# Optimization experiments

Hardware: AMD Instinct MI355X
Metric: run time of the kernel (lower is better)

Reference implementation:

```python
"""One inference step of a hybrid autoregressive decoder trunk (Hymba-style parallel head groups).

Per layer (pre-RMSNorm, plain residual adds):
  x += W_out [ SSD(Mamba-2) head group | multi-scale pooling head group ]( RMSNorm(x) W_in )
  x += MemoryCrossAttention(RMSNorm(x); K/V of 256 memory tokens, 4 heads)
  x += ConvGatedMLP(RMSNorm(x))   (depthwise causal width-3 conv between up-projection and SiLU gate)
then one final RMSNorm.

Inputs (D = D_MODEL, H = 16 SSD heads, P = 64, N = 128, D_XBC = 1536, D_POOL = 1024, D_FF = 2816):
  x_prompt (BATCH, SEQ, D), x_sample (DEC_BATCH, DEC_SEQ, D), mem_prompt (BATCH, 256, D)
  state_ssm      (DEPTH, DEC_BATCH, H, P, N)       SSD recurrent state
  state_ssm_conv (DEPTH, DEC_BATCH, 3, D_XBC)      last 3 pre-conv x/B/C rows
  state_pool     (DEPTH, DEC_BATCH, 15, D_POOL)    last 15 pooling-input rows
  state_ffn_conv (DEPTH, DEC_BATCH, 2, 2*D_FF)     last 2 up-projected rows
  cache_mem_k, cache_mem_v (DEPTH, DEC_BATCH, 256, 4, 256)  memory keys / values
  followed by the weights (leading DEPTH axis) and final_norm (D,).

Returns the tuple
  (y_prompt (BATCH,SEQ,D), y_sample (DEC_BATCH,DEC_SEQ,D),
   ssm_prompt (DEPTH,BATCH,H,P,N), ssm_sample (DEPTH,DEC_BATCH,H,P,N),
   conv_prompt (DEPTH,BATCH,3,D_XBC), conv_sample (DEPTH,DEC_BATCH,3,D_XBC),
   pool_prompt (DEPTH,BATCH,15,D_POOL), pool_sample (DEPTH,DEC_BATCH,15,D_POOL),
   ffn_prompt (DEPTH,BATCH,2,2*D_FF), ffn_sample (DEPTH,DEC_BATCH,2,2*D_FF),
   mem_k_prompt (DEPTH,BATCH,256,4,256), mem_v_prompt (DEPTH,BATCH,256,4,256)).
"""
import math
import jax, jax.numpy as jnp
from jax import lax


D_MODEL = 1024
BATCH = 8
SEQ = 2048
DEPTH = 1
DEC_BATCH = 128
DEC_SEQ = 4
PAST_LEN = 16384

D_SSM = D_MODEL
SSM_HEAD_DIM = 64
SSM_HEADS = D_SSM // SSM_HEAD_DIM
SSM_GROUPS = 2
SSM_STATE = 128
SSM_CONV = 4
SSM_CHUNK = 128
D_XBC = D_SSM + 2 * SSM_GROUPS * SSM_STATE
D_POOL = D_MODEL
POOL_WINDOWS = (2, 4, 8, 16)
POOL_GROUPS = len(POOL_WINDOWS)
POOL_GROUP_DIM = D_POOL // POOL_GROUPS
POOL_HIST = max(POOL_WINDOWS) - 1
D_MIX = D_SSM + D_POOL
D_IN_PROJ = D_SSM + D_XBC + SSM_HEADS + D_POOL
N_MEM = 256
MEM_HEADS = 4
MEM_HEAD_DIM = D_MODEL // MEM_HEADS
D_FF = 2816
FFN_CONV = 3
EPS = 1e-6


def rmsnorm(x, g):
    xf = x.astype(jnp.float32)
    y = xf * lax.rsqrt(jnp.mean(xf * xf, axis=-1, keepdims=True) + EPS)
    return (y * g.astype(jnp.float32)).astype(x.dtype)


def gated_group_rmsnorm(y, z, g):
    shp = y.shape
    t = (y * jax.nn.silu(z)).astype(jnp.float32).reshape(shp[:-1] + (SSM_GROUPS, shp[-1] // SSM_GROUPS))
    t = t * lax.rsqrt(jnp.mean(t * t, axis=-1, keepdims=True) + EPS)
    return (t.reshape(shp) * g.astype(jnp.float32)).astype(y.dtype)


def causal_dwconv(prev, x, w, b):
    width = w.shape[0]
    seqlen = x.shape[1]
    ext = jnp.concatenate([prev, x], axis=1)
    y = b + sum(ext[:, k:k + seqlen] * w[k] for k in range(width))
    return y, ext[:, ext.shape[1] - (width - 1):]


def ssd_chunked(x, dt, a, b_in, c_in, h0):
    '''Exact per-token causal SSD recurrence h_t = exp(dt_t a) h_{t-1} + dt_t x_t B_t^T, y_t = h_t C_t,
    evaluated in chunked (dual) form. x (B,L,H,P), dt (B,L,H), a (H,), b_in/c_in (B,L,G,N), h0 (B,H,P,N).'''
    bsz, seqlen, n_heads, hd = x.shape
    n_groups, n_state = b_in.shape[2], b_in.shape[3]
    rep = n_heads // n_groups
    q = min(SSM_CHUNK, seqlen)
    nc = -(-seqlen // q)
    pad = nc * q - seqlen
    f32 = jnp.float32

    def chunked(t):
        t = jnp.pad(t.astype(f32), [(0, 0), (0, pad)] + [(0, 0)] * (t.ndim - 2))
        return t.reshape((bsz, nc, q) + t.shape[2:])

    xdt = chunked(x * dt[..., None]).reshape(bsz, nc, q, n_groups, rep, hd)
    da = chunked(dt * a).reshape(bsz, nc, q, n_groups, rep)
    bc = chunked(b_in)
    cc = chunked(c_in)
    acs = jnp.cumsum(da, axis=2)
    seg = acs[:, :, :, None] - acs[:, :, None, :]
    causal = jnp.tril(jnp.ones((q, q), dtype=bool))[None, None, :, :, None, None]
    decay = jnp.where(causal, jnp.exp(jnp.where(causal, seg, 0.0)), 0.0)
    cb = jnp.einsum('bclgn,bcsgn->bclsg', cc, bc)
    y_diag = jnp.einsum('bclsg,bclsgr,bcsgrp->bclgrp', cb, decay, xdt)
    decay_end = jnp.exp(acs[:, :, -1:] - acs)
    chunk_states = jnp.einsum('bcsgn,bcsgr,bcsgrp->bcgrpn', bc, decay_end, xdt)
    chunk_decay = jnp.exp(acs[:, :, -1])

    def step(h, inp):
        s, dcy = inp
        return h * dcy[..., None, None] + s, h

    h_init = h0.astype(f32).reshape(bsz, n_groups, rep, hd, n_state)
    h_final, h_prev = lax.scan(step, h_init, (jnp.moveaxis(chunk_states, 1, 0), jnp.moveaxis(chunk_decay, 1, 0)))
    h_prev = jnp.moveaxis(h_prev, 0, 1)
    y_off = jnp.einsum('bclgn,bcgrpn,bclgr->bclgrp', cc, h_prev, jnp.exp(acs))
    y = (y_diag + y_off).reshape(bsz, nc * q, n_heads, hd)[:, :seqlen]
    return y.astype(x.dtype), h_final.reshape(bsz, n_heads, hd, n_state).astype(h0.dtype)


def multiscale_pool(prev, v, start):
    '''Trailing-window means (windows 2/4/8/16 on four channel groups) minus the token, cumulative-sum form.
    prev (B, POOL_HIST, D_POOL) earlier rows, v (B, L, D_POOL), start = absolute position of v[:, 0].'''
    seqlen = v.shape[1]
    ext = jnp.concatenate([prev, v], axis=1)
    cs = jnp.pad(jnp.cumsum(ext.astype(jnp.float32), axis=1), [(0, 0), (1, 0), (0, 0)])
    pos = start + jnp.arange(seqlen)
    e = POOL_HIST + 1
    outs = []
    for gi, w in enumerate(POOL_WINDOWS):
        lo, hi = gi * POOL_GROUP_DIM, (gi + 1) * POOL_GROUP_DIM
        win = cs[:, e:e + seqlen, lo:hi] - cs[:, e - w:e - w + seqlen, lo:hi]
        cnt = jnp.minimum(pos + 1, w).astype(jnp.float32)[None, :, None]
        outs.append(win / cnt)
    pooled = jnp.concatenate(outs, axis=-1) - v.astype(jnp.float32)
    return pooled.astype(v.dtype), ext[:, ext.shape[1] - POOL_HIST:]


def memory_kv(mem, norm_memkv, w_mk, w_mv):
    bsz = mem.shape[0]
    hm = rmsnorm(mem, norm_memkv)
    k = (hm @ w_mk).reshape(bsz, N_MEM, MEM_HEADS, MEM_HEAD_DIM)
    v = (hm @ w_mv).reshape(bsz, N_MEM, MEM_HEADS, MEM_HEAD_DIM)
    return k, v


def hybrid_layer(x, mem_k, mem_v, ssm_h, conv_buf, pool_buf, ffn_buf, start,
                 norm_mix, w_in, ssm_conv_w, ssm_conv_b, ssm_dt_bias, ssm_a_log, ssm_d, ssm_norm,
                 w_pool, pool_scale, w_out, norm_mem, w_mq, w_mo,
                 norm_ffn, w_up, ffn_conv_w, ffn_conv_b, w_down):
    bsz, seqlen, _ = x.shape
    f32 = jnp.float32
    h = rmsnorm(x, norm_mix)
    proj = h @ w_in
    z, xbc, dt_raw, v_pool = jnp.split(proj, [D_SSM, D_SSM + D_XBC, D_SSM + D_XBC + SSM_HEADS], axis=-1)
    xbc, conv_new = causal_dwconv(conv_buf, xbc, ssm_conv_w, ssm_conv_b)
    xbc = jax.nn.silu(xbc)
    xs, b_ssm, c_ssm = jnp.split(xbc, [D_SSM, D_SSM + SSM_GROUPS * SSM_STATE], axis=-1)
    xs = xs.reshape(bsz, seqlen, SSM_HEADS, SSM_HEAD_DIM)
    dt = jax.nn.softplus((dt_raw + ssm_dt_bias).astype(f32))
    a = -jnp.exp(ssm_a_log.astype(f32))
    y, ssm_new = ssd_chunked(xs, dt, a,
                             b_ssm.reshape(bsz, seqlen, SSM_GROUPS, SSM_STATE),
                             c_ssm.reshape(bsz, seqlen, SSM_GROUPS, SSM_STATE), ssm_h)
    y = y + xs * ssm_d[:, None]
    y = gated_group_rmsnorm(y.reshape(bsz, seqlen, D_SSM), z, ssm_norm)
    pooled, pool_new = multiscale_pool(pool_buf, v_pool, start)
    pooled = jnp.einsum('blgc,gcd->blgd', pooled.reshape(bsz, seqlen, POOL_GROUPS, POOL_GROUP_DIM), w_pool)
    pooled = pooled.reshape(bsz, seqlen, D_POOL) * pool_scale
    x = x + jnp.concatenate([y, pooled], axis=-1) @ w_out
    h = rmsnorm(x, norm_mem)
    qm = (h @ w_mq).reshape(bsz, seqlen, MEM_HEADS, MEM_HEAD_DIM)
    s = jnp.einsum('blhd,bmhd->bhlm', qm, mem_k).astype(f32) * (MEM_HEAD_DIM ** -0.5)
    pr = jax.nn.softmax(s, axis=-1).astype(x.dtype)
    o = jnp.einsum('bhlm,bmhd->blhd', pr, mem_v).reshape(bsz, seqlen, D_MODEL)
    x = x + o @ w_mo
    h = rmsnorm(x, norm_ffn)
    u = h @ w_up
    u, ffn_new = causal_dwconv(ffn_buf, u, ffn_conv_w, ffn_conv_b)
    g, val = jnp.split(u, [D_FF], axis=-1)
    x = x + (jax.nn.silu(g) * val) @ w_down
    return x, ssm_new, conv_new, pool_new, ffn_new


def setup_inputs(seed: int = 0) -> dict:
    key = jax.random.key(seed)
    ks = iter(jax.random.split(key, 48))
    f32 = jnp.float32

    def nrm(shape, scale):
        return jax.random.normal(next(ks), shape, f32) * scale

    def gain(shape):
        return 1.0 + nrm(shape, 0.02)

    dt0 = jnp.exp(jax.random.uniform(next(ks), (DEPTH, SSM_HEADS), f32)
                  * (math.log(0.1) - math.log(0.001)) + math.log(0.001))
    dt_bias = dt0 + jnp.log(-jnp.expm1(-dt0))
    a_log = jnp.log(jax.random.uniform(next(ks), (DEPTH, SSM_HEADS), f32, 1.0, 16.0))
    return {
        'x_prompt': nrm((BATCH, SEQ, D_MODEL), 1.0),
        'x_sample': nrm((DEC_BATCH, DEC_SEQ, D_MODEL), 1.0),
        'mem_prompt': nrm((BATCH, N_MEM, D_MODEL), 1.0),
        'state_ssm': nrm((DEPTH, DEC_BATCH, SSM_HEADS, SSM_HEAD_DIM, SSM_STATE), 0.1),
        'state_ssm_conv': nrm((DEPTH, DEC_BATCH, SSM_CONV - 1, D_XBC), 1.0),
        'state_pool': nrm((DEPTH, DEC_BATCH, POOL_HIST, D_POOL), 1.0),
        'state_ffn_conv': nrm((DEPTH, DEC_BATCH, FFN_CONV - 1, 2 * D_FF), 1.0),
        'cache_mem_k': nrm((DEPTH, DEC_BATCH, N_MEM, MEM_HEADS, MEM_HEAD_DIM), 1.0),
        'cache_mem_v': nrm((DEPTH, DEC_BATCH, N_MEM, MEM_HEADS, MEM_HEAD_DIM), 1.0),
        'norm_mix': gain((DEPTH, D_MODEL)),
        'w_in': nrm((DEPTH, D_MODEL, D_IN_PROJ), D_MODEL ** -0.5),
        'ssm_conv_w': nrm((DEPTH, SSM_CONV, D_XBC), 0.5),
        'ssm_conv_b': nrm((DEPTH, D_XBC), 0.02),
        'ssm_dt_bias': dt_bias,
        'ssm_a_log': a_log,
        'ssm_d': 1.0 + nrm((DEPTH, SSM_HEADS), 0.1),
        'ssm_norm': gain((DEPTH, D_SSM)),
        'w_pool': nrm((DEPTH, POOL_GROUPS, POOL_GROUP_DIM, POOL_GROUP_DIM), POOL_GROUP_DIM ** -0.5),
        'pool_scale': 1.0 + nrm((DEPTH, D_POOL), 0.1),
        'w_out': nrm((DEPTH, D_MIX, D_MODEL), D_MIX ** -0.5),
        'norm_mem': gain((DEPTH, D_MODEL)),
        'norm_memkv': gain((DEPTH, D_MODEL)),
        'w_mq': nrm((DEPTH, D_MODEL, D_MODEL), D_MODEL ** -0.5),
        'w_mk': nrm((DEPTH, D_MODEL, D_MODEL), D_MODEL ** -0.5),
        'w_mv': nrm((DEPTH, D_MODEL, D_MODEL), D_MODEL ** -0.5),
        'w_mo': nrm((DEPTH, D_MODEL, D_MODEL), D_MODEL ** -0.5),
        'norm_ffn': gain((DEPTH, D_MODEL)),
        'w_up': nrm((DEPTH, D_MODEL, 2 * D_FF), D_MODEL ** -0.5),
        'ffn_conv_w': nrm((DEPTH, FFN_CONV, 2 * D_FF), 0.5),
        'ffn_conv_b': nrm((DEPTH, 2 * D_FF), 0.02),
        'w_down': nrm((DEPTH, D_FF, D_MODEL), D_FF ** -0.5),
        'final_norm': gain((D_MODEL,)),
    }


def reference(x_prompt, x_sample, mem_prompt, state_ssm, state_ssm_conv, state_pool, state_ffn_conv,
              cache_mem_k, cache_mem_v,
              norm_mix, w_in, ssm_conv_w, ssm_conv_b, ssm_dt_bias, ssm_a_log, ssm_d, ssm_norm,
              w_pool, pool_scale, w_out, norm_mem, norm_memkv, w_mq, w_mk, w_mv, w_mo,
              norm_ffn, w_up, ffn_conv_w, ffn_conv_b, w_down, final_norm):
    layer_params = [norm_mix, w_in, ssm_conv_w, ssm_conv_b, ssm_dt_bias, ssm_a_log, ssm_d, ssm_norm,
                    w_pool, pool_scale, w_out, norm_mem, w_mq, w_mo,
                    norm_ffn, w_up, ffn_conv_w, ffn_conv_b, w_down]
    dtp = x_prompt.dtype
    hp, hs = x_prompt, x_sample
    ssm_p, ssm_s, conv_p, conv_s, pool_p, pool_s, ffn_p, ffn_s, mk_p, mv_p = ([] for _ in range(10))
    for i in range(DEPTH):
        lp = [p[i] for p in layer_params]
        mem_k, mem_v = memory_kv(mem_prompt, norm_memkv[i], w_mk[i], w_mv[i])
        hp, s1, s2, s3, s4 = hybrid_layer(
            hp, mem_k, mem_v,
            jnp.zeros((BATCH, SSM_HEADS, SSM_HEAD_DIM, SSM_STATE), dtp),
            jnp.zeros((BATCH, SSM_CONV - 1, D_XBC), dtp),
            jnp.zeros((BATCH, POOL_HIST, D_POOL), dtp),
            jnp.zeros((BATCH, FFN_CONV - 1, 2 * D_FF), dtp),
            0, *lp)
        ssm_p.append(s1); conv_p.append(s2); pool_p.append(s3); ffn_p.append(s4)
        mk_p.append(mem_k); mv_p.append(mem_v)
        hs, t1, t2, t3, t4 = hybrid_layer(
            hs, cache_mem_k[i], cache_mem_v[i], state_ssm[i], state_ssm_conv[i], state_pool[i],
            state_ffn_conv[i], PAST_LEN, *lp)
        ssm_s.append(t1); conv_s.append(t2); pool_s.append(t3); ffn_s.append(t4)
    y_prompt = rmsnorm(hp, final_norm)
    y_sample = rmsnorm(hs, final_norm)
    return (y_prompt, y_sample,
            jnp.stack(ssm_p), jnp.stack(ssm_s),
            jnp.stack(conv_p), jnp.stack(conv_s),
            jnp.stack(pool_p), jnp.stack(pool_s),
            jnp.stack(ffn_p), jnp.stack(ffn_s),
            jnp.stack(mk_p), jnp.stack(mv_p))
```

## Files before the change

### kernel.hip

```cpp
#include <hip/hip_runtime.h>
#include <hip/hip_cooperative_groups.h>
#include <cstdio>
namespace cg = cooperative_groups;

typedef unsigned short bf16_t;
typedef short bf16x8 __attribute__((ext_vector_type(8)));
typedef short s16x4 __attribute__((ext_vector_type(4)));
typedef float f32x4 __attribute__((ext_vector_type(4)));
typedef unsigned u32x4 __attribute__((ext_vector_type(4)));
typedef unsigned u32x2 __attribute__((ext_vector_type(2)));
#define LDSB __attribute__((address_space(3)))

constexpr int TP = 16384, TS = 512, TT = TP + TS;
constexpr int NTHR = 512;
constexpr int LDS_BYTES = 139264 + 256;
constexpr float EPS = 1e-6f;
#ifndef PHASE_MASK
#define PHASE_MASK 0xFFFF
#endif
#ifndef REPEAT_MASK
#define REPEAT_MASK 0
#endif
#ifndef PROBE3
#define PROBE3 0
#endif
#ifndef EXTRA_SYNCS
#define EXTRA_SYNCS 0
#endif

constexpr size_t O_YP = 0;
constexpr size_t O_YS = O_YP + (size_t)TP * 1024;
constexpr size_t O_SSMP = O_YS + (size_t)TS * 1024;
constexpr size_t O_SSMS = O_SSMP + (size_t)8 * 16 * 64 * 128;
constexpr size_t O_CONVP = O_SSMS + (size_t)128 * 16 * 64 * 128;
constexpr size_t O_CONVS = O_CONVP + (size_t)8 * 3 * 1536;
constexpr size_t O_POOLP = O_CONVS + (size_t)128 * 3 * 1536;
constexpr size_t O_POOLS = O_POOLP + (size_t)8 * 15 * 1024;
constexpr size_t O_FFNP = O_POOLS + (size_t)128 * 15 * 1024;
constexpr size_t O_FFNS = O_FFNP + (size_t)8 * 2 * 5632;
constexpr size_t O_MK = O_FFNS + (size_t)128 * 2 * 5632;
constexpr size_t O_MV = O_MK + (size_t)8 * 256 * 1024;

constexpr size_t W_WIN = 0;
constexpr size_t W_WPOOL = W_WIN + (size_t)3584 * 1024 * 2;
constexpr size_t W_WOUT = W_WPOOL + (size_t)4 * 256 * 256 * 2;
constexpr size_t W_WMQ = W_WOUT + (size_t)1024 * 2048 * 2;
constexpr size_t W_WMK = W_WMQ + (size_t)1024 * 1024 * 2;
constexpr size_t W_WMV = W_WMK + (size_t)1024 * 1024 * 2;
constexpr size_t W_WMO = W_WMV + (size_t)1024 * 1024 * 2;
constexpr size_t W_WUP = W_WMO + (size_t)1024 * 1024 * 2;
constexpr size_t W_WDOWN = W_WUP + (size_t)5632 * 1024 * 2;
constexpr size_t W_H = W_WDOWN + (size_t)1024 * 2816 * 2;
constexpr size_t W_HM = W_H + (size_t)TT * 1024 * 2;
constexpr size_t W_KB = W_HM + (size_t)2048 * 1024 * 2;
constexpr size_t W_VT = W_KB + (size_t)2048 * 1024 * 2;
constexpr size_t W_DT = W_VT + (size_t)2048 * 1024 * 2;
constexpr size_t W_XRES = W_DT + (size_t)TT * 16 * 4;
constexpr size_t W_ARENA = W_XRES + (size_t)TT * 1024 * 4;
constexpr size_t W_Z = W_ARENA;
constexpr size_t W_PROJ2 = W_Z + (size_t)TT * 1024 * 2;
constexpr size_t W_XACT = W_PROJ2 + (size_t)TT * 2560 * 2;
constexpr size_t W_POOLED = W_XACT + (size_t)TT * 1536 * 2;
constexpr size_t W_Y = W_POOLED + (size_t)TT * 1024 * 2;
constexpr size_t W_MIX = W_Y + (size_t)TT * 1024 * 2;
constexpr size_t W_END_A = W_MIX + (size_t)TT * 2048 * 2;
constexpr size_t W_Q = W_PROJ2;
constexpr size_t W_P = W_Q + (size_t)TT * 1024 * 2;
constexpr size_t W_O = W_P + (size_t)TP * 1024 * 2;
constexpr size_t W_U = W_ARENA;
constexpr size_t W_ACT = W_U + (size_t)TT * 5632 * 2;
constexpr size_t W_END_C = W_ACT + (size_t)TT * 2816 * 2;
constexpr size_t W_BAR = W_END_A;
constexpr size_t W_SS1 = W_BAR + 16384;
constexpr size_t W_SS2 = W_SS1 + (size_t)TT * 4;
constexpr size_t W_TOTAL = W_SS2 + (size_t)TT * 4;
static_assert(W_O + (size_t)TT * 1024 * 2 <= W_POOLED, "era B overflow");
static_assert(W_END_C <= W_END_A, "era C overflow");

struct Params {
    const float *x_prompt, *x_sample, *mem_prompt, *state_ssm, *state_conv, *state_pool, *state_ffn, *cache_k, *cache_v;
    const float *norm_mix, *w_in, *conv_w, *conv_b, *dt_bias, *a_log, *ssm_d, *ssm_norm, *w_pool, *pool_scale, *w_out;
    const float *norm_mem, *norm_memkv, *w_mq, *w_mk, *w_mv, *w_mo, *norm_ffn, *w_up, *ffn_w, *ffn_b, *w_down, *final_norm;
    float* out;
    char* ws;
    int ph_lo, ph_hi;
};

typedef const __attribute__((address_space(4))) Params* PP;

__device__ __forceinline__ unsigned pk2(float lo, float hi) { unsigned r; asm("v_cvt_pk_bf16_f32 %0, %1, %2" : "=v"(r) : "v"(lo), "v"(hi)); return r; }
__device__ __forceinline__ bf16_t f2bf(float f) { return (bf16_t)(pk2(f, 0.f) & 0xffffu); }
__device__ __forceinline__ float bf2f(bf16_t b) { return __uint_as_float(((unsigned)b) << 16); }
__device__ __forceinline__ float bflo(unsigned u) { return __uint_as_float(u << 16); }
__device__ __forceinline__ float bfhi(unsigned u) { return __uint_as_float(u & 0xffff0000u); }
__device__ __forceinline__ void unpack8(u32x4 v, float (&f)[8]) {
    f[0] = bflo(v.x); f[1] = bfhi(v.x); f[2] = bflo(v.y); f[3] = bfhi(v.y); f[4] = bflo(v.z); f[5] = bfhi(v.z); f[6] = bflo(v.w); f[7] = bfhi(v.w);
}
__device__ __forceinline__ u32x4 pack8(const float (&f)[8]) { u32x4 r; r.x = pk2(f[0], f[1]); r.y = pk2(f[2], f[3]); r.z = pk2(f[4], f[5]); r.w = pk2(f[6], f[7]); return r; }
__device__ __forceinline__ float wave_sum(float v) {
#pragma unroll
    for (int o = 1; o < 64; o <<= 1) v += __shfl_xor(v, o);
    return v;
}
__device__ __forceinline__ float wave_max(float v) {
#pragma unroll
    for (int o = 1; o < 64; o <<= 1) v = fmaxf(v, __shfl_xor(v, o));
    return v;
}
__device__ __forceinline__ float silu_f(float x) { return x / (1.0f + __expf(-x)); }

constexpr int HTB = 128 * 64 * 2;
__device__ __forceinline__ int lds_byte(int r, int c) { const int st = (r >> 4) * 2 + (c >> 5), rr = r & 15, cc = c & 31, ob = rr * 64 + cc * 2; return st * 1024 + (ob ^ (((ob >> 9) & 1) << 5)); }
__device__ __forceinline__ void stage_rc(int b, int& R, int& C) { const int st = b / 1024, sb = b % 1024, swz = sb ^ (((sb >> 9) & 1) << 5); R = (st >> 1) * 16 + swz / 64; C = (st & 1) * 32 + (swz % 64) / 2; }

enum { E_PROJ = 0, E_MEMKV, E_POOL, E_OUT, E_Q, E_QK, E_PV, E_MO, E_UP, E_DOWN };

template <int EK>
__device__ __forceinline__ float epi_apply(PP P, int row, int col, f32x4 v) {
    char* ws = P->ws;
    if constexpr (EK == E_PROJ) {
        u32x2 o; o.x = pk2(v[0], v[1]); o.y = pk2(v[2], v[3]);
        if (col < 1024) *(u32x2*)((bf16_t*)(ws + W_Z) + (size_t)row * 1024 + col) = o;
        else *(u32x2*)((bf16_t*)(ws + W_PROJ2) + (size_t)row * 2560 + (col - 1024)) = o;
    } else if constexpr (EK == E_MEMKV) {
        if (col < 1024) {
            *(f32x4*)(P->out + O_MK + (size_t)row * 1024 + col) = v;
            u32x2 o; o.x = pk2(v[0], v[1]); o.y = pk2(v[2], v[3]);
            *(u32x2*)((bf16_t*)(ws + W_KB) + (size_t)row * 1024 + col) = o;
        } else {
            const int c = col - 1024;
            *(f32x4*)(P->out + O_MV + (size_t)row * 1024 + c) = v;
            const int b = row >> 8, m = row & 255, hh = c >> 8, d = c & 255;
            bf16_t* vt = (bf16_t*)(ws + W_VT) + ((size_t)(b * 4 + hh) * 256 + d) * 256 + m;
#pragma unroll
            for (int j = 0; j < 4; ++j) vt[j * 256] = f2bf(v[j]);
        }
    } else if constexpr (EK == E_POOL) {
        const f32x4 sc = *(const f32x4*)(P->pool_scale + col);
        u32x2 o; o.x = pk2(v[0] * sc[0], v[1] * sc[1]); o.y = pk2(v[2] * sc[2], v[3] * sc[3]);
        *(u32x2*)((bf16_t*)(ws + W_MIX) + (size_t)row * 2048 + 1024 + col) = o;
    } else if constexpr (EK == E_OUT) {
        const float* xin = row < TP ? P->x_prompt + (size_t)row * 1024 : P->x_sample + (size_t)(row - TP) * 1024;
        const f32x4 x = *(const f32x4*)(xin + col) + v;
        *(f32x4*)((float*)(ws + W_XRES) + (size_t)row * 1024 + col) = x;
        u32x2 o; o.x = pk2(x[0], x[1]); o.y = pk2(x[2], x[3]);
        *(u32x2*)((bf16_t*)(ws + W_H) + (size_t)row * 1024 + col) = o;
        return (x[0] * x[0] + x[1] * x[1]) + (x[2] * x[2] + x[3] * x[3]);
    } else if constexpr (EK == E_Q) {
        u32x2 o; o.x = pk2(v[0], v[1]); o.y = pk2(v[2], v[3]);
        *(u32x2*)((bf16_t*)(ws + W_Q) + (size_t)row * 1024 + col) = o;
    } else if constexpr (EK == E_PV) {
        u32x2 o; o.x = pk2(v[0], v[1]); o.y = pk2(v[2], v[3]);
        *(u32x2*)((bf16_t*)(ws + W_O) + (size_t)row * 1024 + col) = o;
    } else if constexpr (EK == E_MO) {
        float* xr = (float*)(ws + W_XRES) + (size_t)row * 1024 + col;
        const f32x4 x = *(const f32x4*)xr + v;
        *(f32x4*)xr = x;
        u32x2 o; o.x = pk2(x[0], x[1]); o.y = pk2(x[2], x[3]);
        *(u32x2*)((bf16_t*)(ws + W_H) + (size_t)row * 1024 + col) = o;
        return (x[0] * x[0] + x[1] * x[1]) + (x[2] * x[2] + x[3] * x[3]);
    } else if constexpr (EK == E_DOWN) {
        float* xr = (float*)(ws + W_XRES) + (size_t)row * 1024 + col;
        *(f32x4*)xr = *(const f32x4*)xr + v;
    } else if constexpr (EK == E_UP) {
        u32x2 o; o.x = pk2(v[0], v[1]); o.y = pk2(v[2], v[3]);
        *(u32x2*)((bf16_t*)(ws + W_U) + (size_t)row * 5632 + col) = o;
    }
    return 0.f;
}
template <int EK>
__device__ __forceinline__ float epi_rowscale(PP P, int row) {
    if constexpr (EK == E_Q) return rsqrtf(((const float*)(P->ws + W_SS1))[row] * (1.0f / 1024.0f) + EPS) * 0.0625f;
    else if constexpr (EK == E_UP) return rsqrtf(((const float*)(P->ws + W_SS2))[row] * (1.0f / 1024.0f) + EPS);
    else return 1.0f;
}
__device__ __forceinline__ float epi_apply_rt(PP P, int ekind, int row, int col, f32x4 v) {
    switch (ekind) {
    case E_POOL: return epi_apply<E_POOL>(P, row, col, v);
    case E_OUT: return epi_apply<E_OUT>(P, row, col, v);
    case E_Q: return epi_apply<E_Q>(P, row, col, v * epi_rowscale<E_Q>(P, row));
    case E_MO: return epi_apply<E_MO>(P, row, col, v);
    default: return epi_apply<E_DOWN>(P, row, col, v);
    }
}
template <int EK>
__device__ __forceinline__ void epi_loop(PP P, const f32x4 (&acc)[2][2][4][2], int rbase, int cbase, int fq) {
#pragma unroll
    for (int ai = 0; ai < 2; ++ai)
#pragma unroll
        for (int m = 0; m < 4; ++m) {
            const int row = rbase + ai * 128 + m * 16;
            const float rs = epi_rowscale<EK>(P, row);
            float ss = 0.f;
#pragma unroll
            for (int bj = 0; bj < 2; ++bj)
#pragma unroll
                for (int n = 0; n < 2; ++n) {
                    if constexpr (EK == E_Q || EK == E_UP) ss += epi_apply<EK>(P, row, cbase + bj * 128 + n * 16, acc[ai][bj][m][n] * rs);
                    else ss += epi_apply<EK>(P, row, cbase + bj * 128 + n * 16, acc[ai][bj][m][n]);
                }
            if constexpr (EK == E_OUT || EK == E_MO) {
                ss += __shfl_xor(ss, 16); ss += __shfl_xor(ss, 32);
                if (fq == 0) unsafeAtomicAdd((float*)(P->ws + (EK == E_OUT ? W_SS1 : W_SS2)) + row, ss);
            }
        }
}

struct PhaseCfg { const char* A; const char* B; int lda, ldb, K, nbig, nsmall, ncol64, ekind; };
__device__ __forceinline__ PhaseCfg phase_cfg(PP P, int gp) {
    const char* ws = P->ws; PhaseCfg c;
    switch (gp) {
    case 1:  c.A = ws + W_H;      c.B = ws + W_WIN;   c.lda = 1024; c.ldb = 1024; c.K = 1024; c.nbig = 66 * 14 + 64; c.nsmall = 0; c.ncol64 = 56; c.ekind = E_PROJ; break;
    case 3:  c.A = ws + W_POOLED; c.B = ws + W_WPOOL; c.lda = 1024; c.ldb = 256;  c.K = 256;  c.nbig = 256; c.nsmall = 256; c.ncol64 = 16; c.ekind = E_POOL; break;
    case 5:  c.A = ws + W_MIX;    c.B = ws + W_WOUT;  c.lda = 2048; c.ldb = 2048; c.K = 2048; c.nbig = 256; c.nsmall = 256; c.ncol64 = 16; c.ekind = E_OUT; break;
    case 7:  c.A = ws + W_H;      c.B = ws + W_WMQ;   c.lda = 1024; c.ldb = 1024; c.K = 1024; c.nbig = 256; c.nsmall = 256; c.ncol64 = 16; c.ekind = E_Q; break;
    case 8:  c.A = ws + W_Q;      c.B = ws + W_KB;    c.lda = 1024; c.ldb = 1024; c.K = 256;  c.nbig = 256; c.nsmall = 0;   c.ncol64 = 16; c.ekind = E_QK; break;
    case 9:  c.A = ws + W_P;      c.B = ws + W_VT;    c.lda = 1024; c.ldb = 256;  c.K = 256;  c.nbig = 256; c.nsmall = 0;   c.ncol64 = 16; c.ekind = E_PV; break;
    case 10: c.A = ws + W_O;      c.B = ws + W_WMO;   c.lda = 1024; c.ldb = 1024; c.K = 1024; c.nbig = 256; c.nsmall = 256; c.ncol64 = 16; c.ekind = E_MO; break;
    case 12: c.A = ws + W_H;      c.B = ws + W_WUP;   c.lda = 1024; c.ldb = 1024; c.K = 1024; c.nbig = 66 * 22; c.nsmall = 0; c.ncol64 = 88; c.ekind = E_UP; break;
    default: c.A = ws + W_ACT;    c.B = ws + W_WDOWN; c.lda = 2816; c.ldb = 2816; c.K = 2816; c.nbig = 256; c.nsmall = 256; c.ncol64 = 16; c.ekind = E_DOWN; break;
    }
    return c;
}
struct UnitD { const char* A; const char* B; int row0, col0, ekind; };
__device__ __forceinline__ void map_unit(int L, int nM, int nN, int& pm, int& pn) {
    const int nwg = nM * nN, q = nwg >> 3, r = nwg & 7, xcd = L & 7, off = L >> 3;
    const int wgid = (xcd < r ? xcd * (q + 1) : r * (q + 1) + (xcd - r) * q) + off;
    const int nig = 8 * nN, gid = wgid / nig, fm = gid * 8, gsz = (nM - fm) < 8 ? (nM - fm) : 8;
    const int w = wgid - gid * nig;
    pm = fm + w % gsz; pn = w / gsz;
}
__device__ __forceinline__ UnitD unit_decode(PP P, const PhaseCfg& c, int gp, int L) {
    UnitD d; d.ekind = c.ekind;
    int pm, pn;
    switch (gp) {
    case 1:
        if (L < 924) { map_unit(L, 66, 14, pm, pn); d.A = c.A + (size_t)pm * 256 * 2048; d.B = c.B + (size_t)pn * 256 * 2048; }
        else { map_unit(L - 924, 8, 8, pm, pn); d.A = P->ws + W_HM + (size_t)pm * 256 * 2048; d.B = P->ws + W_WMK + (size_t)pn * 256 * 2048; d.ekind = E_MEMKV; }
        break;
    case 3: map_unit(L, 64, 4, pm, pn); d.A = c.A + (size_t)pm * 256 * 2048 + pn * 512; d.B = c.B + (size_t)pn * 131072; break;
    case 8: map_unit(L, 64, 4, pm, pn); d.A = c.A + (size_t)pm * 256 * 2048 + pn * 512; d.B = c.B + (size_t)(pm >> 3) * 256 * 2048 + pn * 512; break;
    case 9: map_unit(L, 64, 4, pm, pn); d.A = c.A + (size_t)pm * 256 * 2048 + pn * 512; d.B = c.B + (size_t)((pm >> 3) * 4 + pn) * 131072; break;
    case 12: map_unit(L, 66, 22, pm, pn); d.A = c.A + (size_t)pm * 256 * 2048; d.B = c.B + (size_t)pn * 256 * 2048; break;
    default: map_unit(L, 64, 4, pm, pn); d.A = c.A + (size_t)pm * 256 * c.lda * 2; d.B = c.B + (size_t)pn * 256 * c.ldb * 2; break;
    }
    d.row0 = pm * 256; d.col0 = pn * 256;
    return d;
}

__device__ __forceinline__ void gemm_phase(PP P, int gp, char* shm_g, int lb, int blk, int nblk, const int tid) {
    LDSB unsigned char* lds = (LDSB unsigned char*)shm_g;
    const int wid = __builtin_amdgcn_readfirstlane(tid >> 6), lane = tid & 63, wr = wid >> 2, wc = wid & 3, fr = lane & 15, fq = lane >> 4;
    const PhaseCfg cfg = phase_cfg(P, gp);
    const int K = cfg.K, nt = K / 64;
    unsigned voffA, voffB;
    { int R, C; stage_rc(tid * 16, R, C); voffA = (unsigned)(R * cfg.lda + C) * 2u; voffB = (unsigned)(R * cfg.ldb + C) * 2u; }
    const size_t qstepvoffA = (size_t)64 * cfg.lda * 2, qstepvoffB = (size_t)64 * cfg.ldb * 2;
    const size_t kstep = 128;
    const size_t hstepA = (size_t)128 * cfg.lda * 2, hstepB = (size_t)128 * cfg.ldb * 2;
    const unsigned ldsw = (unsigned)wid * 1024u;
    const int aoff = lds_byte(wr * 64 + fr, fq * 8), boff = lds_byte(wc * 32 + fr, fq * 8);
    const bool chain = (cfg.ekind != E_QK);
#define G_SA(b, h) (((b) * 2 + (h)) * HTB)
#define G_SB(b, h) ((4 + (b) * 2 + (h)) * HTB)
#define G_STAGE(bufoff, gbase, voff) do { \
        __builtin_amdgcn_global_load_lds((const unsigned*)((const char*)(gbase) + (voff)), (LDSB unsigned*)(lds + (bufoff) + ldsw), 16, 0, 0); \
        __builtin_amdgcn_global_load_lds((const unsigned*)((const char*)(gbase) + qstep##voff + (voff)), (LDSB unsigned*)(lds + (bufoff) + ldsw + 8192), 16, 0, 0); } while (0)
#define G_LDA(dst, b, h) do { _Pragma("unroll") for (int m = 0; m < 4; ++m) _Pragma("unroll") for (int k = 0; k < 2; ++k) dst[m][k] = *(const LDSB bf16x8*)(lds + G_SA(b, h) + aoff + m * 2048 + k * 1024); } while (0)
#define G_LDB(dst, b, h) do { _Pragma("unroll") for (int n = 0; n < 2; ++n) _Pragma("unroll") for (int k = 0; k < 2; ++k) dst[n][k] = *(const LDSB bf16x8*)(lds + G_SB(b, h) + boff + n * 2048 + k * 1024); } while (0)
#define G_MMA(ai, bj, Af, Bf) do { __builtin_amdgcn_s_setprio(1); _Pragma("unroll") for (int m = 0; m < 4; ++m) _Pragma("unroll") for (int n = 0; n < 2; ++n) _Pragma("unroll") for (int k = 0; k < 2; ++k) \
        acc[ai][bj][m][n] = __builtin_amdgcn_mfma_f32_16x16x32_bf16(Bf[n][k], Af[m][k], acc[ai][bj][m][n], 0, 0, 0); __builtin_amdgcn_s_setprio(0); } while (0)
#define G_WAIT_V(n) asm volatile("s_waitcnt vmcnt(" #n ")" ::: "memory")
#define G_WAIT_L(n) asm volatile("s_waitcnt lgkmcnt(" #n ")" ::: "memory")
#define G_BAR __builtin_amdgcn_s_barrier()
#define G_SCHED __builtin_amdgcn_sched_barrier(0)
    int u = blk;
    while (u < cfg.nbig) {
        UnitD cur = unit_decode(P, cfg, gp, u);
        f32x4 acc[2][2][4][2];
#pragma unroll
        for (int a = 0; a < 2; ++a)
#pragma unroll
            for (int b = 0; b < 2; ++b)
#pragma unroll
                for (int m = 0; m < 4; ++m)
#pragma unroll
                    for (int n = 0; n < 2; ++n) acc[a][b][m][n] = (f32x4){0.f, 0.f, 0.f, 0.f};
        bf16x8 At[4][2], B0[2][2], B1[2][2];
        const char* cA = cur.A; const char* cB = cur.B;
        G_STAGE(G_SB(0, 0), cB, voffB); G_STAGE(G_SA(0, 0), cA, voffA); G_STAGE(G_SB(0, 1), cB + hstepB, voffB); G_STAGE(G_SA(0, 1), cA + hstepA, voffA);
        if (wr == 1) G_BAR;
        G_WAIT_V(4); G_BAR;
        G_STAGE(G_SB(1, 0), cB + kstep, voffB); G_STAGE(G_SA(1, 0), cA + kstep, voffA); G_STAGE(G_SB(1, 1), cB + hstepB + kstep, voffB);
        G_WAIT_V(6); G_BAR;
        for (;;) {
            const bool has_next = chain && (u + nblk < cfg.nbig);
            UnitD nxt = cur;
            if (has_next) nxt = unit_decode(P, cfg, gp, u + nblk);
            const char* nA = nxt.A; const char* nB = nxt.B;
            for (int t = 0; t < nt; t += 2) {
                const bool last = (t == nt - 2);
                const char* a1 = cA + (size_t)(t + 1) * kstep;
                const char* a2 = last ? nA : cA + (size_t)(t + 2) * kstep; const char* b2 = last ? nB : cB + (size_t)(t + 2) * kstep;
                const char* a3 = a2 + kstep; const char* b3 = b2 + kstep;
                G_LDB(B0, 0, 0); G_SCHED; G_LDA(At, 0, 0); G_STAGE(G_SA(1, 1), a1 + hstepA, voffA);
                G_WAIT_L(8); G_BAR; G_WAIT_L(0); G_MMA(0, 0, At, B0); G_BAR; G_SCHED;
                G_LDB(B1, 0, 1); G_STAGE(G_SB(0, 0), b2, voffB);
                G_BAR; G_WAIT_L(0); G_MMA(0, 1, At, B1); G_BAR;
                G_LDA(At, 0, 1); G_STAGE(G_SA(0, 0), a2, voffA);
                G_BAR; G_WAIT_L(0); G_MMA(1, 0, At, B0); G_BAR; G_SCHED;
                G_STAGE(G_SB(0, 1), b2 + hstepB, voffB);
                G_WAIT_V(6); G_BAR; G_MMA(1, 1, At, B1); G_BAR;
                G_LDB(B0, 1, 0); G_SCHED; G_LDA(At, 1, 0); G_STAGE(G_SA(0, 1), a2 + hstepA, voffA);
                G_WAIT_L(8); G_BAR; G_WAIT_L(0); G_MMA(0, 0, At, B0); G_BAR; G_SCHED;
                G_LDB(B1, 1, 1); G_STAGE(G_SB(1, 0), b3, voffB);
                G_BAR; G_WAIT_L(0); G_MMA(0, 1, At, B1); G_BAR;
                G_LDA(At, 1, 1); G_STAGE(G_SA(1, 0), a3, voffA);
                G_BAR; G_WAIT_L(0); G_MMA(1, 0, At, B0); G_BAR; G_SCHED;
                G_STAGE(G_SB(1, 1), b3 + hstepB, voffB);
                G_WAIT_V(6); G_BAR; G_MMA(1, 1, At, B1); G_BAR;
            }
            if (chain) {
                const int rbase = cur.row0 + wr * 64 + fr, cbase = cur.col0 + wc * 32 + fq * 4;
                switch (cur.ekind) {
                case E_PROJ: epi_loop<E_PROJ>(P, acc, rbase, cbase, fq); break;
                case E_MEMKV: epi_loop<E_MEMKV>(P, acc, rbase, cbase, fq); break;
                case E_POOL: epi_loop<E_POOL>(P, acc, rbase, cbase, fq); break;
                case E_OUT: epi_loop<E_OUT>(P, acc, rbase, cbase, fq); break;
                case E_Q: epi_loop<E_Q>(P, acc, rbase, cbase, fq); break;
                case E_PV: epi_loop<E_PV>(P, acc, rbase, cbase, fq); break;
                case E_MO: epi_loop<E_MO>(P, acc, rbase, cbase, fq); break;
                case E_UP: epi_loop<E_UP>(P, acc, rbase, cbase, fq); break;
                default: epi_loop<E_DOWN>(P, acc, rbase, cbase, fq); break;
                }
            }
            if (!has_next) break;
#pragma unroll
            for (int a = 0; a < 2; ++a)
#pragma unroll
                for (int b = 0; b < 2; ++b)
#pragma unroll
                    for (int m = 0; m < 4; ++m)
#pragma unroll
                        for (int n = 0; n < 2; ++n) acc[a][b][m][n] = (f32x4){0.f, 0.f, 0.f, 0.f};
            cur = nxt; cA = nA; cB = nB; u += nblk;
        }
        G_WAIT_V(0);
        if (wr == 0) G_BAR;
        G_BAR;
        if (!chain) {
            float* redm = (float*)(shm_g + 131072);
            float* reds = (float*)(shm_g + 135168);
#pragma unroll
            for (int ai = 0; ai < 2; ++ai)
#pragma unroll
                for (int m = 0; m < 4; ++m) {
                    float t = -3.0e38f;
#pragma unroll
                    for (int bj = 0; bj < 2; ++bj)
#pragma unroll
                        for (int n = 0; n < 2; ++n)
#pragma unroll
                            for (int j = 0; j < 4; ++j) t = fmaxf(t, acc[ai][bj][m][n][j]);
                    t = fmaxf(t, __shfl_xor(t, 16)); t = fmaxf(t, __shfl_xor(t, 32));
                    if (fq == 0) redm[(ai * 128 + wr * 64 + m * 16 + fr) * 4 + wc] = t;
                }
            __syncthreads();
#pragma unroll
            for (int ai = 0; ai < 2; ++ai)
#pragma unroll
                for (int m = 0; m < 4; ++m) {
                    const f32x4 r = *(const f32x4*)(redm + (ai * 128 + wr * 64 + m * 16 + fr) * 4);
                    const float M = fmaxf(fmaxf(r[0], r[1]), fmaxf(r[2], r[3]));
                    float s = 0.f;
#pragma unroll
                    for (int bj = 0; bj < 2; ++bj)
#pragma unroll
                        for (int n = 0; n < 2; ++n)
#pragma unroll
                            for (int j = 0; j < 4; ++j) { const float e = __expf(acc[ai][bj][m][n][j] - M); acc[ai][bj][m][n][j] = e; s += e; }
                    s += __shfl_xor(s, 16); s += __shfl_xor(s, 32);
                    if (fq == 0) reds[(ai * 128 + wr * 64 + m * 16 + fr) * 4 + wc] = s;
                }
            __syncthreads();
#pragma unroll
            for (int ai = 0; ai < 2; ++ai)
#pragma unroll
                for (int m = 0; m < 4; ++m) {
                    const int rl = ai * 128 + wr * 64 + m * 16 + fr;
                    const f32x4 r = *(const f32x4*)(reds + rl * 4);
                    const float inv = 1.0f / ((r[0] + r[1]) + (r[2] + r[3]));
                    bf16_t* prow = (bf16_t*)(P->ws + W_P) + (size_t)(cur.row0 + rl) * 1024 + cur.col0;
#pragma unroll
                    for (int bj = 0; bj < 2; ++bj)
#pragma unroll
                        for (int n = 0; n < 2; ++n) {
                            const f32x4 v = acc[ai][bj][m][n];
                            u32x2 o; o.x = pk2(v[0] * inv, v[1] * inv); o.y = pk2(v[2] * inv, v[3] * inv);
                            *(u32x2*)(prow + bj * 128 + wc * 32 + n * 16 + fq * 4) = o;
                        }
                }
            __syncthreads();
        }
        u += nblk;
    }
#undef G_SA
#undef G_SB
#undef G_STAGE
#undef G_LDA
#undef G_LDB
#undef G_MMA
    const int rot = cfg.nbig % nblk;
    for (int s0 = (lb - rot + nblk) % nblk; s0 < cfg.nsmall; s0 += nblk) {
        const int pr = s0 / cfg.ncol64, pc = s0 % cfg.ncol64;
        const int row0 = TP + pr * 32, col0 = pc * 64;
        const bf16_t* Ab = (const bf16_t*)cfg.A + (size_t)row0 * cfg.lda;
        const bf16_t* Bb;
        if (gp == 3) { const int g = pc >> 2; Ab += g * 256; Bb = (const bf16_t*)cfg.B + (size_t)g * 65536 + (size_t)(col0 - g * 256) * 256; }
        else Bb = (const bf16_t*)cfg.B + (size_t)col0 * cfg.ldb;
        const int kw = K >> 3, nks = kw >> 5;
        f32x4 acc[2][4];
#pragma unroll
        for (int mi = 0; mi < 2; ++mi)
#pragma unroll
            for (int ni = 0; ni < 4; ++ni) acc[mi][ni] = (f32x4){0.f, 0.f, 0.f, 0.f};
        const bf16_t* ap = Ab + (size_t)fr * cfg.lda + wid * kw + fq * 8;
        const bf16_t* bp = Bb + (size_t)fr * cfg.ldb + wid * kw + fq * 8;
        for (int ks = 0; ks < nks; ++ks) {
            bf16x8 a[2], b[4];
#pragma unroll
            for (int mi = 0; mi < 2; ++mi) a[mi] = *(const bf16x8*)(ap + (size_t)mi * 16 * cfg.lda + ks * 32);
#pragma unroll
            for (int ni = 0; ni < 4; ++ni) b[ni] = *(const bf16x8*)(bp + (size_t)ni * 16 * cfg.ldb + ks * 32);
#pragma unroll
            for (int mi = 0; mi < 2; ++mi)
#pragma unroll
                for (int ni = 0; ni < 4; ++ni) acc[mi][ni] = __builtin_amdgcn_mfma_f32_16x16x32_bf16(b[ni], a[mi], acc[mi][ni], 0, 0, 0);
        }
        float* red = (float*)shm_g;
#pragma unroll
        for (int mi = 0; mi < 2; ++mi)
#pragma unroll
            for (int ni = 0; ni < 4; ++ni) *(f32x4*)(red + wid * 2048 + (mi * 16 + fr) * 64 + ni * 16 + fq * 4) = acc[mi][ni];
        __syncthreads();
        {
            const int r = tid >> 4, c = (tid & 15) * 4;
            f32x4 v = *(const f32x4*)(red + r * 64 + c);
#pragma unroll
            for (int w = 1; w < 8; ++w) v += *(const f32x4*)(red + w * 2048 + r * 64 + c);
            float ss = epi_apply_rt(P, cfg.ekind, row0 + r, col0 + c, v);
            if (cfg.ekind == E_OUT || cfg.ekind == E_MO) {
                ss += __shfl_xor(ss, 1); ss += __shfl_xor(ss, 2); ss += __shfl_xor(ss, 4); ss += __shfl_xor(ss, 8);
                if ((tid & 15) == 0) unsafeAtomicAdd((float*)(P->ws + (cfg.ekind == E_OUT ? W_SS1 : W_SS2)) + row0 + r, ss);
            }
        }
        __syncthreads();
    }
}

__device__ __forceinline__ void tr_tile(const float* __restrict__ src, int ld_src, bf16_t* __restrict__ dst, int ld_dst, int k0, int n0s, int n0d, float* tile, const int tid, const float* __restrict__ gain = nullptr) {
    { const int kr = tid >> 4, nc = (tid & 15) * 4;
#pragma unroll
      for (int i = 0; i < 2; ++i) { const int k = kr + i * 32; f32x4 v = *(const f32x4*)(src + (size_t)(k0 + k) * ld_src + n0s + nc); if (gain) v *= gain[k0 + k];
          tile[k * 65 + nc + 0] = v[0]; tile[k * 65 + nc + 1] = v[1]; tile[k * 65 + nc + 2] = v[2]; tile[k * 65 + nc + 3] = v[3]; } }
    __syncthreads();
    { const int n = tid >> 3, k8 = (tid & 7) * 8; float f[8];
#pragma unroll
      for (int e = 0; e < 8; ++e) f[e] = tile[(k8 + e) * 65 + n];
      *(u32x4*)(dst + (size_t)(n0d + n) * ld_dst + k0 + k8) = pack8(f); }
    __syncthreads();
}

__device__ __forceinline__ void phase_prep(PP P, char* shm, int blk, int nblk, const int tid) {
    const int wid = tid >> 6, lane = tid & 63;
    float* tile = (float*)shm;
    float* wdt = (float*)(shm + 32768);
    for (int i = blk * NTHR + tid; i < 2 * TT; i += nblk * NTHR) ((float*)(P->ws + W_SS1))[i] = 0.f;
    for (int i = tid; i < 1024 * 16; i += NTHR) { const int k = i >> 4, hd = i & 15; wdt[hd * 1024 + k] = P->w_in[(size_t)k * 3600 + 2560 + hd]; }
    __syncthreads();
    char* ws = P->ws;
    for (int it = blk; it < TT / 8 + 2048 / 8; it += nblk) {
        const bool ismem = it >= TT / 8;
        const int row = (ismem ? it - TT / 8 : it) * 8 + wid;
        const float* xr = ismem ? P->mem_prompt + (size_t)row * 1024 : (row < TP ? P->x_prompt + (size_t)row * 1024 : P->x_sample + (size_t)(row - TP) * 1024);
        const float* gg = ismem ? P->norm_memkv : P->norm_mix;
        bf16_t* orow = (bf16_t*)(ws + (ismem ? W_HM : W_H)) + (size_t)row * 1024;
        f32x4 xv[4]; float ss = 0.f;
#pragma unroll
        for (int j = 0; j < 4; ++j) { xv[j] = *(const f32x4*)(xr + j * 256 + lane * 4); ss += xv[j][0] * xv[j][0] + xv[j][1] * xv[j][1] + xv[j][2] * xv[j][2] + xv[j][3] * xv[j][3]; }
        ss = wave_sum(ss);
        const float rstd = rsqrtf(ss * (1.0f / 1024.0f) + EPS);
#pragma unroll
        for (int j = 0; j < 4; ++j) { const f32x4 g4 = *(const f32x4*)(gg + j * 256 + lane * 4); xv[j] = xv[j] * rstd * g4;
            u32x2 o; o.x = pk2(xv[j][0], xv[j][1]); o.y = pk2(xv[j][2], xv[j][3]); *(u32x2*)(orow + j * 256 + lane * 4) = o; }
        if (!ismem) {
            float mine = 0.f;
#pragma unroll
            for (int hd = 0; hd < 16; ++hd) {
                float acc = 0.f;
#pragma unroll
                for (int j = 0; j < 4; ++j) { const f32x4 w4 = *(const f32x4*)(wdt + hd * 1024 + j * 256 + lane * 4); acc += xv[j][0] * w4[0] + xv[j][1] * w4[1] + xv[j][2] * w4[2] + xv[j][3] * w4[3]; }
                acc = wave_sum(acc);
                if (lane == hd) mine = acc;
            }
            if (lane < 16) { const float x = mine + P->dt_bias[lane]; const float ey = __expf(-fabsf(x)); const float l1p = ey < 0.03f ? ey * (1.0f - ey * (0.5f - ey * (0.33333333f - 0.25f * ey))) : __logf(1.0f + ey); const float sp = fmaxf(x, 0.f) + l1p; ((float*)(ws + W_DT))[(size_t)row * 16 + lane] = sp; }
        }
    }
    __syncthreads();
    for (int it = blk; it < 4608; it += nblk) {
        int i = it;
        if (i < 896) { const int kt = i / 56, ntl = i % 56; const int n0d = ntl * 64; const int n0s = n0d < 2560 ? n0d : n0d + 16; tr_tile(P->w_in, 3600, (bf16_t*)(ws + W_WIN), 1024, kt * 64, n0s, n0d, tile, tid); continue; }
        i -= 896;
        if (i < 64) { const int g = i >> 4, kt = (i >> 2) & 3, ntl = i & 3; tr_tile(P->w_pool + (size_t)g * 65536, 256, (bf16_t*)(ws + W_WPOOL) + (size_t)g * 65536, 256, kt * 64, ntl * 64, ntl * 64, tile, tid); continue; }
        i -= 64;
        if (i < 512) { const int kt = i >> 4, ntl = i & 15; tr_tile(P->w_out, 1024, (bf16_t*)(ws + W_WOUT), 2048, kt * 64, ntl * 64, ntl * 64, tile, tid); continue; }
        i -= 512;
        if (i < 1024) { const int wsel = i >> 8, r = i & 255, kt = r >> 4, ntl = r & 15;
            const float* src = wsel == 0 ? P->w_mq : wsel == 1 ? P->w_mk : wsel == 2 ? P->w_mv : P->w_mo;
            bf16_t* dst = (bf16_t*)(ws + (wsel == 0 ? W_WMQ : wsel == 1 ? W_WMK : wsel == 2 ? W_WMV : W_WMO));
            tr_tile(src, 1024, dst, 1024, kt * 64, ntl * 64, ntl * 64, tile, tid, wsel == 0 ? P->norm_mem : nullptr); continue; }
        i -= 1024;
        if (i < 1408) { const int kt = i / 88, ntl = i % 88; tr_tile(P->w_up, 5632, (bf16_t*)(ws + W_WUP), 1024, kt * 64, ntl * 64, ntl * 64, tile, tid, P->norm_ffn); continue; }
        i -= 1408;
        { const int kt = i >> 4, ntl = i & 15; tr_tile(P->w_down, 1024, (bf16_t*)(ws + W_WDOWN), 2816, kt * 64, ntl * 64, ntl * 64, tile, tid); }
    }
}

__device__ __forceinline__ u32x4 ld8(const bf16_t* p) { return *(const u32x4*)p; }

__device__ __forceinline__ void phase_convpool(PP P, int gtid, int nthreads) {
    char* ws = P->ws;
    const bf16_t* proj2 = (const bf16_t*)(ws + W_PROJ2);
    bf16_t* xact = (bf16_t*)(ws + W_XACT);
    bf16_t* pooled = (bf16_t*)(ws + W_POOLED);
    for (int idx = gtid; idx < 1152 * 320; idx += nthreads) {
        const int run = idx / 320, cg = idx % 320;
        const bool samp = run >= 1024;
        int t0, len, bidx, tl0;
        if (!samp) { t0 = run * 16; len = 16; bidx = t0 >> 11; tl0 = t0 & 2047; } else { bidx = run - 1024; t0 = TP + bidx * 4; len = 4; tl0 = 0; }
        if (cg < 192) {
            const int c0 = cg * 8;
            float w0[8], w1[8], w2[8], w3[8], bs[8], h0[8], h1[8], h2[8];
#pragma unroll
            for (int e = 0; e < 8; ++e) { w0[e] = P->conv_w[c0 + e]; w1[e] = P->conv_w[1536 + c0 + e]; w2[e] = P->conv_w[3072 + c0 + e]; w3[e] = P->conv_w[4608 + c0 + e]; bs[e] = P->conv_b[c0 + e]; }
            if (samp) {
#pragma unroll
                for (int e = 0; e < 8; ++e) { h0[e] = P->state_conv[(size_t)(bidx * 3 + 0) * 1536 + c0 + e]; h1[e] = P->state_conv[(size_t)(bidx * 3 + 1) * 1536 + c0 + e]; h2[e] = P->state_conv[(size_t)(bidx * 3 + 2) * 1536 + c0 + e]; }
            } else if (tl0 > 0) {
                unpack8(ld8(proj2 + (size_t)(t0 - 3) * 2560 + c0), h0); unpack8(ld8(proj2 + (size_t)(t0 - 2) * 2560 + c0), h1); unpack8(ld8(proj2 + (size_t)(t0 - 1) * 2560 + c0), h2);
            } else {
#pragma unroll
                for (int e = 0; e < 8; ++e) { h0[e] = 0.f; h1[e] = 0.f; h2[e] = 0.f; }
            }
#pragma unroll 4
            for (int j = 0; j < len; ++j) {
                float x3[8], y[8]; unpack8(ld8(proj2 + (size_t)(t0 + j) * 2560 + c0), x3);
#pragma unroll
                for (int e = 0; e < 8; ++e) { const float v = bs[e] + w0[e] * h0[e] + w1[e] * h1[e] + w2[e] * h2[e] + w3[e] * x3[e]; y[e] = silu_f(v); }
                *(u32x4*)(xact + (size_t)(t0 + j) * 1536 + c0) = pack8(y);
                if (samp) { if (j >= 1) { float* o = P->out + O_CONVS + (size_t)(bidx * 3 + j - 1) * 1536 + c0;
#pragma unroll
                        for (int e = 0; e < 8; ++e) o[e] = x3[e]; } }
                else { const int tl = tl0 + j; if (tl >= 2045) { float* o = P->out + O_CONVP + (size_t)(bidx * 3 + tl - 2045) * 1536 + c0;
#pragma unroll
                        for (int e = 0; e < 8; ++e) o[e] = x3[e]; } }
#pragma unroll
                for (int e = 0; e < 8; ++e) { h0[e] = h1[e]; h1[e] = h2[e]; h2[e] = x3[e]; }
            }
        } else {
            const int c0 = (cg - 192) * 8; const int win = 2 << (c0 >> 8);
            const bf16_t* vp = proj2 + 1536 + c0;
            const float* prev = P->state_pool + (size_t)bidx * 15 * 1024 + c0;
            float sum[8];
#pragma unroll
            for (int e = 0; e < 8; ++e) sum[e] = 0.f;
            if (samp) {
                for (int jj = 1; jj < win; ++jj) {
#pragma unroll
                    for (int e = 0; e < 8; ++e) sum[e] += prev[(size_t)(15 - jj) * 1024 + e]; }
                float* o = P->out + O_POOLS + (size_t)bidx * 15 * 1024 + c0;
                for (int i = 0; i < 11; ++i) {
#pragma unroll
                    for (int e = 0; e < 8; ++e) o[(size_t)i * 1024 + e] = prev[(size_t)(i + 4) * 1024 + e]; }
            } else if (tl0 > 0) {
                for (int jj = 1; jj < win; ++jj) { float v[8]; unpack8(ld8(vp + (size_t)(t0 - jj) * 2560), v);
#pragma unroll
                    for (int e = 0; e < 8; ++e) sum[e] += v[e]; }
            }
            for (int j = 0; j < len; ++j) {
                float v[8], o8[8]; unpack8(ld8(vp + (size_t)(t0 + j) * 2560), v);
                const int tl = tl0 + j;
                const float inv = 1.0f / (float)(samp ? win : (tl + 1 < win ? tl + 1 : win));
#pragma unroll
                for (int e = 0; e < 8; ++e) { sum[e] += v[e]; o8[e] = sum[e] * inv - v[e]; }
                *(u32x4*)(pooled + (size_t)(t0 + j) * 1024 + c0) = pack8(o8);
                const int to = j - win + 1;
                if (samp) {
                    if (to >= 0) { float q[8]; unpack8(ld8(vp + (size_t)(t0 + to) * 2560), q);
#pragma unroll
                        for (int e = 0; e < 8; ++e) sum[e] -= q[e]; }
                    else {
#pragma unroll
                        for (int e = 0; e < 8; ++e) sum[e] -= prev[(size_t)(15 + to) * 1024 + e]; }
                    float* o = P->out + O_POOLS + (size_t)(bidx * 15 + 11 + j) * 1024 + c0;
#pragma unroll
                    for (int e = 0; e < 8; ++e) o[e] = v[e];
                } else {
                    if (tl0 + to >= 0) { float q[8]; unpack8(ld8(vp + (size_t)(t0 + to) * 2560), q);
#pragma unroll
                        for (int e = 0; e < 8; ++e) sum[e] -= q[e]; }
                    if (tl >= 2033) { float* o = P->out + O_POOLP + (size_t)(bidx * 15 + tl - 2033) * 1024 + c0;
#pragma unroll
                        for (int e = 0; e < 8; ++e) o[e] = v[e]; }
                }
            }
        }
    }
}

constexpr int CS_STR = 136;
constexpr int X_STR = 40;
__device__ __forceinline__ s16x4 tr_read(const bf16_t* p) { return __builtin_bit_cast(s16x4, __builtin_amdgcn_ds_read_tr16_b64_v4i16((LDSB s16x4*)p)); }

#define LDS_BARRIER() asm volatile("s_waitcnt lgkmcnt(0)\n\ts_barrier" ::: "memory")
__device__ __forceinline__ void ssd_prompt(PP P, int item, char* shm, const int tid) {
    const int w = tid >> 6, lane = tid & 63, fr = lane & 15, fq = lane >> 4;
    const int b = item >> 5, hd = (item >> 1) & 15, ph = item & 1, g = hd >> 3;
    const float a = -expf(P->a_log[hd]);
    const float Dh = P->ssm_d[hd];
    char* ws = P->ws;
    const bf16_t* xact = (const bf16_t*)(ws + W_XACT);
    const float* dtb = (const float*)(ws + W_DT);
    bf16_t* ybuf = (bf16_t*)(ws + W_Y);
    bf16_t* Cs = (bf16_t*)(shm);
    bf16_t* Bs = (bf16_t*)(shm + 34816);
    bf16_t* Gs = (bf16_t*)(shm + 69632);
    bf16_t* Xd = (bf16_t*)(shm + 104448);
    bf16_t* X2 = (bf16_t*)(shm + 104448 + 10240);
    bf16_t* Hs = (bf16_t*)(shm + 124928);
    float* acs = (float*)(shm + 133632);
    float* dts = (float*)(shm + 134144);
    f32x4 Hacc[2];
    Hacc[0] = (f32x4){0.f, 0.f, 0.f, 0.f}; Hacc[1] = (f32x4){0.f, 0.f, 0.f, 0.f};
    const int q4 = fr >> 2, p4 = fr & 3;
    u32x4 pc[4], pb[4], px; float pd0, pd1;
    const int ls = tid >> 4, ln8 = (tid & 15) * 8;
    const int xs = tid >> 2, xp8 = (tid & 3) * 8;
#define SSD_PREFETCH(cc) do { const int _t0 = b * 2048 + (cc) * 128; \
        _Pragma("unroll") for (int i = 0; i < 4; ++i) { const bf16_t* src = xact + (size_t)(_t0 + ls + i * 32) * 1536 + g * 128 + ln8; pc[i] = *(const u32x4*)(src + 1280); pb[i] = *(const u32x4*)(src + 1024); } \
        px = *(const u32x4*)(xact + (size_t)(_t0 + xs) * 1536 + hd * 64 + ph * 32 + xp8); \
        pd0 = dtb[(size_t)(_t0 + 2 * lane) * 16 + hd]; pd1 = dtb[(size_t)(_t0 + 2 * lane + 1) * 16 + hd]; } while (0)
    SSD_PREFETCH(0);
    for (int c = 0; c < 16; ++c) {
        const int t0 = b * 2048 + c * 128;
        if (w == 0) {
            const float d0 = pd0, d1 = pd1;
            const float s = (d0 + d1) * a; float v = s;
#pragma unroll
            for (int off = 1; off < 64; off <<= 1) { const float t = __shfl_up(v, off); if (lane >= off) v += t; }
            const float excl = v - s;
            acs[2 * lane] = excl + d0 * a; acs[2 * lane + 1] = v; dts[2 * lane] = d0; dts[2 * lane + 1] = d1;
        }
#pragma unroll
        for (int pt = 0; pt < 2; ++pt)
#pragma unroll
            for (int j = 0; j < 4; ++j) Hs[(pt * 16 + fq * 4 + j) * CS_STR + w * 16 + fr] = f2bf(Hacc[pt][j]);
#pragma unroll
        for (int i = 0; i < 4; ++i) { *(u32x4*)(Cs + (ls + i * 32) * CS_STR + ln8) = pc[i]; *(u32x4*)(Bs + (ls + i * 32) * CS_STR + ln8) = pb[i]; }
        LDS_BARRIER();
        {
            float x[8], xa[8], xb[8]; unpack8(px, x);
            const float dtv = dts[xs], dec = __expf(acs[127] - acs[xs]) * dtv;
#pragma unroll
            for (int e = 0; e < 8; ++e) { xa[e] = x[e] * dtv; xb[e] = x[e] * dec; }
            *(u32x4*)(Xd + xs * X_STR + xp8) = pack8(xa);
            *(u32x4*)(X2 + xs * X_STR + xp8) = pack8(xb);
        }
        if (c < 15) SSD_PREFETCH(c + 1);
        bf16x8 Cf[4];
#pragma unroll
        for (int kk = 0; kk < 4; ++kk) Cf[kk] = *(const bf16x8*)(Cs + (w * 16 + fr) * CS_STR + kk * 32 + fq * 8);
        const int nst = (w | 1) + 1;
#pragma unroll
        for (int st = 0; st < 8; ++st) {
            if (st < nst) {
                f32x4 ga = (f32x4){0.f, 0.f, 0.f, 0.f};
#pragma unroll
                for (int kk = 0; kk < 4; ++kk) { const bf16x8 Bf = *(const bf16x8*)(Bs + (st * 16 + fr) * CS_STR + kk * 32 + fq * 8); ga = __builtin_amdgcn_mfma_f32_16x16x32_bf16(Cf[kk], Bf, ga, 0, 0, 0); }
                const int s = st * 16 + fr; const float as = acs[s];
#pragma unroll
                for (int j = 0; j < 4; ++j) { const int l = w * 16 + fq * 4 + j; const float val = (s <= l) ? ga[j] * __expf(acs[l] - as) : 0.f; Gs[l * CS_STR + s] = f2bf(val); }
            }
        }
        LDS_BARRIER();
        {
            f32x4 Yd[2], Yo[2];
            Yd[0] = Yd[1] = Yo[0] = Yo[1] = (f32x4){0.f, 0.f, 0.f, 0.f};
            const int nkk = (w >> 1) + 1;
#pragma unroll
            for (int kk = 0; kk < 4; ++kk) {
                if (kk < nkk) {
                    const bf16x8 Gf = *(const bf16x8*)(Gs + (w * 16 + fr) * CS_STR + kk * 32 + fq * 8);
#pragma unroll
                    for (int pt = 0; pt < 2; ++pt) {
                        const bf16_t* base = Xd + (kk * 32 + fq * 8 + q4) * X_STR + pt * 16 + p4 * 4;
                        bf16x8 Xf; Xf.lo = tr_read(base); Xf.hi = tr_read(base + 4 * X_STR);
                        Yd[pt] = __builtin_amdgcn_mfma_f32_16x16x32_bf16(Gf, Xf, Yd[pt], 0, 0, 0);
                    }
                }
            }
#pragma unroll
            for (int kk = 0; kk < 4; ++kk)
#pragma unroll
                for (int pt = 0; pt < 2; ++pt) { const bf16x8 Hf = *(const bf16x8*)(Hs + (pt * 16 + fr) * CS_STR + kk * 32 + fq * 8); Yo[pt] = __builtin_amdgcn_mfma_f32_16x16x32_bf16(Cf[kk], Hf, Yo[pt], 0, 0, 0); }
#pragma unroll
            for (int j = 0; j < 4; ++j) {
                const int l = w * 16 + fq * 4 + j; const float el = __expf(acs[l]); const float rdt = Dh / dts[l];
#pragma unroll
                for (int pt = 0; pt < 2; ++pt) {
                    const int pl = pt * 16 + fr;
                    const float xr = bf2f(Xd[l * X_STR + pl]);
                    ybuf[(size_t)(t0 + l) * 1024 + hd * 64 + ph * 32 + pl] = f2bf(Yd[pt][j] + el * Yo[pt][j] + rdt * xr);
                }
            }
        }
        {
            const float dc = __expf(acs[127]);
            Hacc[0] *= dc; Hacc[1] *= dc;
#pragma unroll
            for (int kk = 0; kk < 4; ++kk) {
                const bf16_t* bb = Bs + (kk * 32 + fq * 8 + q4) * CS_STR + w * 16 + p4 * 4;
                bf16x8 Bf; Bf.lo = tr_read(bb); Bf.hi = tr_read(bb + 4 * CS_STR);
#pragma unroll
                for (int pt = 0; pt < 2; ++pt) {
                    const bf16_t* xb = X2 + (kk * 32 + fq * 8 + q4) * X_STR + pt * 16 + p4 * 4;
                    bf16x8 Xf; Xf.lo = tr_read(xb); Xf.hi = tr_read(xb + 4 * X_STR);
                    Hacc[pt] = __builtin_amdgcn_mfma_f32_16x16x32_bf16(Xf, Bf, Hacc[pt], 0, 0, 0);
                }
            }
        }
        LDS_BARRIER();
    }
#undef SSD_PREFETCH
    float* so = P->out + O_SSMP + ((size_t)(b * 16 + hd) * 64 + ph * 32) * 128;
#pragma unroll
    for (int pt = 0; pt < 2; ++pt)
#pragma unroll
        for (int j = 0; j < 4; ++j) so[(size_t)(pt * 16 + fq * 4 + j) * 128 + w * 16 + fr] = Hacc[pt][j];
}

__device__ __forceinline__ void ssd_sample(PP P, int item, const int tid) {
    const int b = item >> 4, hd = item & 15, g = hd >> 3;
    const int p = tid >> 3, n0 = (tid & 7) * 16;
    const float a = -expf(P->a_log[hd]);
    const float Dh = P->ssm_d[hd];
    char* ws = P->ws;
    const bf16_t* xact = (const bf16_t*)(ws + W_XACT);
    const float* dtb = (const float*)(ws + W_DT);
    bf16_t* ybuf = (bf16_t*)(ws + W_Y);
    const size_t sidx = ((size_t)(b * 16 + hd) * 64 + p) * 128 + n0;
    float h[16];
#pragma unroll
    for (int i = 0; i < 4; ++i) { const f32x4 v = *(const f32x4*)(P->state_ssm + sidx + i * 4); h[i * 4] = v[0]; h[i * 4 + 1] = v[1]; h[i * 4 + 2] = v[2]; h[i * 4 + 3] = v[3]; }
#pragma unroll
    for (int i = 0; i < 4; ++i) {
        const int t = TP + b * 4 + i;
        const float xv = bf2f(xact[(size_t)t * 1536 + hd * 64 + p]);
        const float dtv = dtb[(size_t)t * 16 + hd];
        const float dA = __expf(dtv * a), dx = dtv * xv;
        float Bv[16], Cv[16];
        { float t8[8]; unpack8(ld8(xact + (size_t)t * 1536 + 1024 + g * 128 + n0), t8);
#pragma unroll
          for (int e = 0; e < 8; ++e) Bv[e] = t8[e];
          unpack8(ld8(xact + (size_t)t * 1536 + 1024 + g * 128 + n0 + 8), t8);
#pragma unroll
          for (int e = 0; e < 8; ++e) Bv[8 + e] = t8[e];
          unpack8(ld8(xact + (size_t)t * 1536 + 1280 + g * 128 + n0), t8);
#pragma unroll
          for (int e = 0; e < 8; ++e) Cv[e] = t8[e];
          unpack8(ld8(xact + (size_t)t * 1536 + 1280 + g * 128 + n0 + 8), t8);
#pragma unroll
          for (int e = 0; e < 8; ++e) Cv[8 + e] = t8[e]; }
        float part = 0.f;
#pragma unroll
        for (int e = 0; e < 16; ++e) { h[e] = h[e] * dA + dx * Bv[e]; part += h[e] * Cv[e]; }
        part += __shfl_xor(part, 1); part += __shfl_xor(part, 2); part += __shfl_xor(part, 4);
        if ((tid & 7) == 0) ybuf[(size_t)t * 1024 + hd * 64 + p] = f2bf(part + Dh * xv);
    }
    float* so = P->out + O_SSMS + sidx;
#pragma unroll
    for (int i = 0; i < 4; ++i) *(f32x4*)(so + i * 4) = (f32x4){h[i * 4], h[i * 4 + 1], h[i * 4 + 2], h[i * 4 + 3]};
}

__device__ __forceinline__ void phase_gatednorm(PP P, int gw, int nw, const int tid) {
    const int lane = tid & 63;
    char* ws = P->ws;
    const bf16_t* ybuf = (const bf16_t*)(ws + W_Y); const bf16_t* zbuf = (const bf16_t*)(ws + W_Z);
    bf16_t* mix = (bf16_t*)(ws + W_MIX);
    for (int row = gw; row < TT; row += nw) {
        float t[4][4]; float ss0 = 0.f, ss1 = 0.f;
#pragma unroll
        for (int j = 0; j < 4; ++j) {
            const u32x2 yv = *(const u32x2*)(ybuf + (size_t)row * 1024 + j * 256 + lane * 4);
            const u32x2 zv = *(const u32x2*)(zbuf + (size_t)row * 1024 + j * 256 + lane * 4);
            const float y0 = bflo(yv.x), y1 = bfhi(yv.x), y2 = bflo(yv.y), y3 = bfhi(yv.y);
            const float z0 = bflo(zv.x), z1 = bfhi(zv.x), z2 = bflo(zv.y), z3 = bfhi(zv.y);
            t[j][0] = y0 * silu_f(z0); t[j][1] = y1 * silu_f(z1); t[j][2] = y2 * silu_f(z2); t[j][3] = y3 * silu_f(z3);
            const float q = t[j][0] * t[j][0] + t[j][1] * t[j][1] + t[j][2] * t[j][2] + t[j][3] * t[j][3];
            if (j < 2) ss0 += q; else ss1 += q;
        }
        ss0 = wave_sum(ss0); ss1 = wave_sum(ss1);
        const float r0 = rsqrtf(ss0 * (1.0f / 512.0f) + EPS), r1 = rsqrtf(ss1 * (1.0f / 512.0f) + EPS);
#pragma unroll
        for (int j = 0; j < 4; ++j) {
            const float r = j < 2 ? r0 : r1;
            const f32x4 g4 = *(const f32x4*)(P->ssm_norm + j * 256 + lane * 4);
            u32x2 o; o.x = pk2(t[j][0] * r * g4[0], t[j][1] * r * g4[1]); o.y = pk2(t[j][2] * r * g4[2], t[j][3] * r * g4[3]);
            *(u32x2*)(mix + (size_t)row * 2048 + j * 256 + lane * 4) = o;
        }
    }
}

__device__ __forceinline__ void phase_norm(PP P, const float* gain, bool final_out, int gw, int nw, const int tid) {
    const int lane = tid & 63;
    char* ws = P->ws;
    const float* xres = (const float*)(ws + W_XRES);
    for (int row = gw; row < TT; row += nw) {
        f32x4 xv[4]; float ss = 0.f;
#pragma unroll
        for (int j = 0; j < 4; ++j) { xv[j] = *(const f32x4*)(xres + (size_t)row * 1024 + j * 256 + lane * 4); ss += xv[j][0] * xv[j][0] + xv[j][1] * xv[j][1] + xv[j][2] * xv[j][2] + xv[j][3] * xv[j][3]; }
        ss = wave_sum(ss);
        const float rstd = rsqrtf(ss * (1.0f / 1024.0f) + EPS);
#pragma unroll
        for (int j = 0; j < 4; ++j) {
            const f32x4 g4 = *(const f32x4*)(gain + j * 256 + lane * 4);
            const f32x4 y = xv[j] * rstd * g4;
            if (final_out) *(f32x4*)(P->out + O_YP + (size_t)row * 1024 + j * 256 + lane * 4) = y;
            else { u32x2 o; o.x = pk2(y[0], y[1]); o.y = pk2(y[2], y[3]); *(u32x2*)((bf16_t*)(ws + W_H) + (size_t)row * 1024 + j * 256 + lane * 4) = o; }
        }
    }
}

__device__ __forceinline__ void attn_sample(PP P, int item, char* shm, const int tid) {
    const int w = tid >> 6, lane = tid & 63, fr = lane & 15, fq = lane >> 4;
    const int b = item >> 2, hh = item & 3;
    char* ws = P->ws;
    const bf16_t* qb = (const bf16_t*)(ws + W_Q);
    float* sc = (float*)shm;
    float* part = (float*)(shm + 4096);
    bf16x8 qf[8];
#pragma unroll
    for (int kk = 0; kk < 8; ++kk) {
        bf16x8 z = {0, 0, 0, 0, 0, 0, 0, 0};
        if (fr < 4) z = *(const bf16x8*)(qb + (size_t)(TP + b * 4 + fr) * 1024 + hh * 256 + kk * 32 + fq * 8);
        qf[kk] = z;
    }
#pragma unroll
    for (int mt = 0; mt < 2; ++mt) {
        const int key = w * 32 + mt * 16 + fr;
        const float* kp = P->cache_k + ((size_t)(b * 256 + key) * 4 + hh) * 256 + fq * 8;
        f32x4 acc = (f32x4){0.f, 0.f, 0.f, 0.f};
#pragma unroll
        for (int kk = 0; kk < 8; ++kk) {
            const f32x4 k0 = *(const f32x4*)(kp + kk * 32), k1 = *(const f32x4*)(kp + kk * 32 + 4);
            u32x4 pk; pk.x = pk2(k0[0], k0[1]); pk.y = pk2(k0[2], k0[3]); pk.z = pk2(k1[0], k1[1]); pk.w = pk2(k1[2], k1[3]);
            acc = __builtin_amdgcn_mfma_f32_16x16x32_bf16(qf[kk], __builtin_bit_cast(bf16x8, pk), acc, 0, 0, 0);
        }
        if (fq == 0) {
#pragma unroll
            for (int j = 0; j < 4; ++j) sc[j * 256 + w * 32 + mt * 16 + fr] = acc[j];
        }
    }
    __syncthreads();
    if (w < 4) {
        f32x4 s = *(const f32x4*)(sc + w * 256 + lane * 4);
        float m = fmaxf(fmaxf(s[0], s[1]), fmaxf(s[2], s[3])); m = wave_max(m);
        s[0] = __expf(s[0] - m); s[1] = __expf(s[1] - m); s[2] = __expf(s[2] - m); s[3] = __expf(s[3] - m);
        float su = (s[0] + s[1]) + (s[2] + s[3]); su = wave_sum(su);
        const float inv = 1.0f / su;
        *(f32x4*)(sc + w * 256 + lane * 4) = s * inv;
    }
    __syncthreads();
    {
        f32x4 o[4];
#pragma unroll
        for (int i = 0; i < 4; ++i) o[i] = (f32x4){0.f, 0.f, 0.f, 0.f};
        const float* vp = P->cache_v + ((size_t)(b * 256 + w * 32) * 4 + hh) * 256 + lane * 4;
#pragma unroll 8
        for (int mm = 0; mm < 32; ++mm) {
            const f32x4 v = *(const f32x4*)(vp + (size_t)mm * 1024);
#pragma unroll
            for (int i = 0; i < 4; ++i) o[i] += sc[i * 256 + w * 32 + mm] * v;
        }
#pragma unroll
        for (int i = 0; i < 4; ++i) *(f32x4*)(part + (w * 4 + i) * 256 + lane * 4) = o[i];
    }
    __syncthreads();
    {
        const int i = tid >> 7, d2 = (tid & 127) * 2;
        float s0 = 0.f, s1 = 0.f;
#pragma unroll
        for (int ww = 0; ww < 8; ++ww) { s0 += part[(ww * 4 + i) * 256 + d2]; s1 += part[(ww * 4 + i) * 256 + d2 + 1]; }
        *(unsigned*)((bf16_t*)(ws + W_O) + (size_t)(TP + b * 4 + i) * 1024 + hh * 256 + d2) = pk2(s0, s1);
    }
    __syncthreads();
}

__device__ __forceinline__ void phase_ffnconv(PP P, int gtid, int nthreads) {
    char* ws = P->ws;
    const bf16_t* u = (const bf16_t*)(ws + W_U);
    bf16_t* act = (bf16_t*)(ws + W_ACT);
    for (int idx = gtid; idx < 1152 * 352; idx += nthreads) {
        const int run = idx / 352, cg = idx % 352;
        const bool samp = run >= 1024;
        int t0, len, bidx, tl0;
        if (!samp) { t0 = run * 16; len = 16; bidx = t0 >> 11; tl0 = t0 & 2047; } else { bidx = run - 1024; t0 = TP + bidx * 4; len = 4; tl0 = 0; }
        const int cgc = cg * 8, cvc = 2816 + cg * 8;
        float wg0[8], wg1[8], wg2[8], wv0[8], wv1[8], wv2[8], bg[8], bv[8], hg0[8], hg1[8], hv0[8], hv1[8];
#pragma unroll
        for (int e = 0; e < 8; ++e) {
            wg0[e] = P->ffn_w[cgc + e]; wg1[e] = P->ffn_w[5632 + cgc + e]; wg2[e] = P->ffn_w[11264 + cgc + e];
            wv0[e] = P->ffn_w[cvc + e]; wv1[e] = P->ffn_w[5632 + cvc + e]; wv2[e] = P->ffn_w[11264 + cvc + e];
            bg[e] = P->ffn_b[cgc + e]; bv[e] = P->ffn_b[cvc + e];
        }
        if (samp) {
#pragma unroll
            for (int e = 0; e < 8; ++e) {
                hg0[e] = P->state_ffn[(size_t)(bidx * 2 + 0) * 5632 + cgc + e]; hg1[e] = P->state_ffn[(size_t)(bidx * 2 + 1) * 5632 + cgc + e];
                hv0[e] = P->state_ffn[(size_t)(bidx * 2 + 0) * 5632 + cvc + e]; hv1[e] = P->state_ffn[(size_t)(bidx * 2 + 1) * 5632 + cvc + e];
            }
        } else if (tl0 > 0) {
            unpack8(ld8(u + (size_t)(t0 - 2) * 5632 + cgc), hg0); unpack8(ld8(u + (size_t)(t0 - 1) * 5632 + cgc), hg1);
            unpack8(ld8(u + (size_t)(t0 - 2) * 5632 + cvc), hv0); unpack8(ld8(u + (size_t)(t0 - 1) * 5632 + cvc), hv1);
        } else {
#pragma unroll
            for (int e = 0; e < 8; ++e) { hg0[e] = 0.f; hg1[e] = 0.f; hv0[e] = 0.f; hv1[e] = 0.f; }
        }
#pragma unroll 4
        for (int j = 0; j < len; ++j) {
            float ug[8], uv[8], o8[8];
            unpack8(ld8(u + (size_t)(t0 + j) * 5632 + cgc), ug); unpack8(ld8(u + (size_t)(t0 + j) * 5632 + cvc), uv);
#pragma unroll
            for (int e = 0; e < 8; ++e) {
                const float gc = bg[e] + wg0[e] * hg0[e] + wg1[e] * hg1[e] + wg2[e] * ug[e];
                const float vc = bv[e] + wv0[e] * hv0[e] + wv1[e] * hv1[e] + wv2[e] * uv[e];
                o8[e] = silu_f(gc) * vc;
            }
            *(u32x4*)(act + (size_t)(t0 + j) * 2816 + cgc) = pack8(o8);
            float* o = nullptr;
            if (samp) { if (j >= 2) o = P->out + O_FFNS + (size_t)(bidx * 2 + j - 2) * 5632; }
            else { const int tl = tl0 + j; if (tl >= 2046) o = P->out + O_FFNP + (size_t)(bidx * 2 + tl - 2046) * 5632; }
            if (o) {
#pragma unroll
                for (int e = 0; e < 8; ++e) { o[cgc + e] = ug[e]; o[cvc + e] = uv[e]; }
            }
#pragma unroll
            for (int e = 0; e < 8; ++e) { hg0[e] = hg1[e]; hg1[e] = ug[e]; hv0[e] = hv1[e]; hv1[e] = uv[e]; }
        }
    }
}

#define XB_TMO      128
#define XB_XCNT(j)  (256  + 64 * (j))
#define XB_XSUB(j)  (1280 + 64 * (j))
#define XB_XGEN(j)  (2304 + 64 * (j))
#define XB_TOP      3328
#define XB_TOPGEN   3392
#define XCD_BAR_WORDS 3456
#define XB_SPIN_CAP (1u << 18)
__device__ __forceinline__ unsigned xb_ld(unsigned* p)              { return __hip_atomic_load(p, __ATOMIC_RELAXED, __HIP_MEMORY_SCOPE_AGENT); }
__device__ __forceinline__ unsigned xb_add(unsigned* p, unsigned v) { return __hip_atomic_fetch_add(p, v, __ATOMIC_RELAXED, __HIP_MEMORY_SCOPE_AGENT); }
__device__ __forceinline__ unsigned xb_xcc_id() { return (unsigned)__builtin_amdgcn_s_getreg((3 << 11) | 20) & 0xFu; }
#define XB_SPIN(cond, bar) do { unsigned _sp = 0; while (cond) { __builtin_amdgcn_s_sleep(1); \
    if ((++_sp & 255u) == 0u) { if (xb_ld(&(bar)[XB_TMO])) break; if (_sp > XB_SPIN_CAP) { atomicAdd(&(bar)[XB_TMO], 1u); break; } } } } while (0)
__device__ __forceinline__ void xcd_barrier_complete(unsigned* bar, unsigned x, unsigned& nloc, unsigned& nx) {
    const unsigned G = gridDim.x;
    unsigned sum, cnt, mine, sp = 0u;
    for (;;) {
        sum = 0u; cnt = 0u; mine = 0u;
#pragma unroll
        for (unsigned j = 0; j < 16; ++j) { const unsigned c = xb_ld(&bar[XB_XCNT(j)]); sum += c; cnt += (c > 0u) ? 1u : 0u; mine = (j == x) ? c : mine; }
        if (sum == G) break;
        __builtin_amdgcn_s_sleep(1);
        if ((++sp & 255u) == 0u) { if (xb_ld(&bar[XB_TMO])) break; if (sp > XB_SPIN_CAP) { atomicAdd(&bar[XB_TMO], 1u); break; } }
    }
    nloc = mine > 0u ? mine : 1u; nx = cnt > 0u ? cnt : 1u;
}
__device__ __forceinline__ void xcd_barrier(unsigned* bar, volatile LDSB unsigned* st, const int tid) {
    asm volatile("s_waitcnt vmcnt(0)" ::: "memory");
    __syncthreads();
    if (tid == 0) {
        const unsigned x = xb_xcc_id();
        __builtin_amdgcn_s_waitcnt(0);
        unsigned nloc = st[0], nx = st[1];
        if (nloc == 0u) { xcd_barrier_complete(bar, x, nloc, nx); st[0] = nloc; st[1] = nx; }
        const unsigned old = xb_add(&bar[XB_XSUB(x)], 1u);
        const unsigned gen = old / nloc;
        if (old + 1u == (gen + 1u) * nloc) {
            __builtin_amdgcn_fence(__ATOMIC_RELEASE, "agent");
            asm volatile("s_waitcnt vmcnt(0)" ::: "memory");
            const unsigned og = xb_add(&bar[XB_TOP], 1u);
            const unsigned tg = og / nx;
            if (og + 1u == (tg + 1u) * nx) xb_add(&bar[XB_TOPGEN], 1u);
            else XB_SPIN(xb_ld(&bar[XB_TOPGEN]) == tg, bar);
            __builtin_amdgcn_fence(__ATOMIC_ACQUIRE, "agent");
            xb_add(&bar[XB_XGEN(x)], 1u);
            asm volatile("s_waitcnt vmcnt(0)" ::: "memory");
        } else {
            XB_SPIN(xb_ld(&bar[XB_XGEN(x)]) == gen, bar);
            __builtin_amdgcn_fence(__ATOMIC_ACQUIRE, "agent");
            asm volatile("s_waitcnt vmcnt(0)" ::: "memory");
        }
    }
    __syncthreads();
}

extern __shared__ __attribute__((aligned(16))) char smem[];

__global__ void __launch_bounds__(NTHR) hybrid_fwd(Params Pin) {
    char* shm = smem;
    volatile LDSB unsigned* bst = (volatile LDSB unsigned*)(smem + 139264);
    if (threadIdx.x == 0) { bst[0] = 0u; bst[1] = 0u; (void)xb_add((unsigned*)(Pin.ws + W_BAR) + XB_XCNT(xb_xcc_id()), 1u); }
    __syncthreads();
    for (int ph = Pin.ph_lo; ph < Pin.ph_hi; ++ph) {
        if (ph == 6 || ph == 11) continue;
        const int reps = ((REPEAT_MASK >> ph) & 1) ? 2 : 1;
        for (int rep = 0; rep < reps; ++rep) {
        if (rep > 0) xcd_barrier((unsigned*)(Pin.ws + W_BAR), bst, threadIdx.x);
        int tid = threadIdx.x, blk = blockIdx.x, nblk = gridDim.x;
        asm volatile("" : "+v"(tid));
        asm volatile("" : "+s"(blk), "+s"(nblk));
        PP P = (PP)__builtin_amdgcn_kernarg_segment_ptr();
        asm volatile("" : "+s"(P));
        const int lb = (blk & 7) * (nblk >> 3) + (blk >> 3);
        const int gtid = blk * NTHR + tid, nthreads = nblk * NTHR;
        const int gw = blk * 8 + (tid >> 6), nw = nblk * 8;
        switch (ph) {
#if PHASE_MASK & 1
        case 0: phase_prep(P, shm, blk, nblk, tid); break;
#endif
#if PHASE_MASK & 4
        case 2: phase_convpool(P, gtid, nthreads); break;
#endif
#if PHASE_MASK & 8
        case 3:
            for (int r3 = 0; r3 < (PROBE3 == 1 ? 2 : 1); ++r3) { for (int it = blk; it < 256; it += nblk) ssd_prompt(P, it, shm, tid); }
            for (int r3 = 0; r3 < (PROBE3 == 2 ? 2 : 1); ++r3) { for (int it = blk; it < 2048; it += nblk) ssd_sample(P, it, tid); }
            break;
#endif
#if PHASE_MASK & 16
        case 4: phase_gatednorm(P, gw, nw, tid); break;
#endif
#if PHASE_MASK & 64
        case 6: phase_norm(P, P->norm_mem, false, gw, nw, tid); break;
        case 11: phase_norm(P, P->norm_ffn, false, gw, nw, tid); break;
        case 15: phase_norm(P, P->final_norm, true, gw, nw, tid); break;
#endif
#if PHASE_MASK & 8192
        case 13: phase_ffnconv(P, gtid, nthreads); break;
#endif
        default: break;
        }
#if PHASE_MASK & 2
        if (ph == 1 || ph == 3 || ph == 5 || ph == 7 || ph == 8 || ph == 9 || ph == 10 || ph == 12 || ph == 14) gemm_phase(P, ph, shm, lb, blk, nblk, tid);
#endif
#if PHASE_MASK & 256
        if (ph == 9) { for (int it = blk; it < 512; it += nblk) attn_sample(P, it, shm, tid); }
#endif
        }
        if (ph + 1 < Pin.ph_hi && ph != 8) xcd_barrier((unsigned*)(Pin.ws + W_BAR), bst, threadIdx.x);
        if (ph == 8) { asm volatile("s_waitcnt vmcnt(0)" ::: "memory"); __syncthreads(); }
        if (EXTRA_SYNCS && ph == 0) { for (int i = 0; i < EXTRA_SYNCS; ++i) xcd_barrier((unsigned*)(Pin.ws + W_BAR), bst, threadIdx.x); }
    }
}

extern "C" void kernel_launch(void* const* d_in, const int* in_sizes, int n_in, void* d_out, int out_size, void* d_ws, size_t ws_size, hipStream_t stream) {
    static int grid_blocks = 0;
    if (!grid_blocks) {
        int dev = 0, cus = 0, per_cu = 0;
        hipGetDevice(&dev);
        hipDeviceGetAttribute(&cus, hipDeviceAttributeMultiprocessorCount, dev);
        hipFuncSetAttribute((const void*)hybrid_fwd, hipFuncAttributeMaxDynamicSharedMemorySize, LDS_BYTES);
        hipOccupancyMaxActiveBlocksPerMultiprocessor(&per_cu, hybrid_fwd, NTHR, LDS_BYTES);
        if (per_cu < 1) per_cu = 1;
        grid_blocks = cus * 1;
        grid_blocks &= ~7;
        if (grid_blocks < 8) grid_blocks = 8;
    }
    Params p{};
    const float* const* in = (const float* const*)d_in;
    p.x_prompt = in[0]; p.x_sample = in[1]; p.mem_prompt = in[2]; p.state_ssm = in[3]; p.state_conv = in[4]; p.state_pool = in[5]; p.state_ffn = in[6];
    p.cache_k = in[7]; p.cache_v = in[8]; p.norm_mix = in[9]; p.w_in = in[10]; p.conv_w = in[11]; p.conv_b = in[12]; p.dt_bias = in[13]; p.a_log = in[14];
    p.ssm_d = in[15]; p.ssm_norm = in[16]; p.w_pool = in[17]; p.pool_scale = in[18]; p.w_out = in[19]; p.norm_mem = in[20]; p.norm_memkv = in[21];
    p.w_mq = in[22]; p.w_mk = in[23]; p.w_mv = in[24]; p.w_mo = in[25]; p.norm_ffn = in[26]; p.w_up = in[27]; p.ffn_w = in[28]; p.ffn_b = in[29];
    p.w_down = in[30]; p.final_norm = in[31];
    p.out = (float*)d_out; p.ws = (char*)d_ws; p.ph_lo = 0; p.ph_hi = 16;
    hipMemsetAsync((char*)d_ws + W_BAR, 0, 16384, stream);
    void* args[] = {&p};
    hipError_t e = hipLaunchCooperativeKernel((const void*)hybrid_fwd, dim3(grid_blocks), dim3(NTHR), args, LDS_BYTES, stream);
    if (e != hipSuccess) fprintf(stderr, "cooperative launch failed: %s (grid %d)\n", hipGetErrorString(e), grid_blocks);
}
```

Baseline: 1.374 ms.

## Drop fp32 residual buffer, batch loads across conv, SSD-sample, attention and GEMM paths

Removes the fp32 residual stream and keeps the residual only in the bf16 hidden buffer, with the down-projection epilogue now also accumulating row sum-of-squares so the final norm reads bf16 plus a precomputed sum. It also hoists and batches global loads in the conv/pool, FFN conv, SSD sample (two items per pass) and attention sample paths, unrolls the split-K GEMM inner loop by four, and uses nontemporal loads and stores for streamed state. The aim is less memory traffic and more loads in flight. Keeping the residual in bf16 lowers precision and may change numerical results.

Result: faster. 1.284 ms (-6.5%).

```diff
diff --git a/kernel.hip b/kernel.hip
--- a/kernel.hip
+++ b/kernel.hip
@@ -73,7 +73,8 @@
 constexpr size_t W_BAR = W_END_A;
 constexpr size_t W_SS1 = W_BAR + 16384;
 constexpr size_t W_SS2 = W_SS1 + (size_t)TT * 4;
-constexpr size_t W_TOTAL = W_SS2 + (size_t)TT * 4;
+constexpr size_t W_SS3 = W_SS2 + (size_t)TT * 4;
+constexpr size_t W_TOTAL = W_SS3 + (size_t)TT * 4;
 static_assert(W_O + (size_t)TT * 1024 * 2 <= W_POOLED, "era B overflow");
 static_assert(W_END_C <= W_END_A, "era C overflow");
 
@@ -142,7 +143,6 @@
     } else if constexpr (EK == E_OUT) {
         const float* xin = row < TP ? P->x_prompt + (size_t)row * 1024 : P->x_sample + (size_t)(row - TP) * 1024;
         const f32x4 x = *(const f32x4*)(xin + col) + v;
-        *(f32x4*)((float*)(ws + W_XRES) + (size_t)row * 1024 + col) = x;
         u32x2 o; o.x = pk2(x[0], x[1]); o.y = pk2(x[2], x[3]);
         *(u32x2*)((bf16_t*)(ws + W_H) + (size_t)row * 1024 + col) = o;
         return (x[0] * x[0] + x[1] * x[1]) + (x[2] * x[2] + x[3] * x[3]);
@@ -152,16 +152,13 @@
     } else if constexpr (EK == E_PV) {
         u32x2 o; o.x = pk2(v[0], v[1]); o.y = pk2(v[2], v[3]);
         *(u32x2*)((bf16_t*)(ws + W_O) + (size_t)row * 1024 + col) = o;
-    } else if constexpr (EK == E_MO) {
-        float* xr = (float*)(ws + W_XRES) + (size_t)row * 1024 + col;
-        const f32x4 x = *(const f32x4*)xr + v;
-        *(f32x4*)xr = x;
+    } else if constexpr (EK == E_MO || EK == E_DOWN) {
+        u32x2* hp = (u32x2*)((bf16_t*)(ws + W_H) + (size_t)row * 1024 + col);
+        const u32x2 hv = *hp;
+        const f32x4 x = (f32x4){bflo(hv.x), bfhi(hv.x), bflo(hv.y), bfhi(hv.y)} + v;
         u32x2 o; o.x = pk2(x[0], x[1]); o.y = pk2(x[2], x[3]);
-        *(u32x2*)((bf16_t*)(ws + W_H) + (size_t)row * 1024 + col) = o;
+        *hp = o;
         return (x[0] * x[0] + x[1] * x[1]) + (x[2] * x[2] + x[3] * x[3]);
-    } else if constexpr (EK == E_DOWN) {
-        float* xr = (float*)(ws + W_XRES) + (size_t)row * 1024 + col;
-        *(f32x4*)xr = *(const f32x4*)xr + v;
     } else if constexpr (EK == E_UP) {
         u32x2 o; o.x = pk2(v[0], v[1]); o.y = pk2(v[2], v[3]);
         *(u32x2*)((bf16_t*)(ws + W_U) + (size_t)row * 5632 + col) = o;
@@ -199,9 +196,9 @@
                     if constexpr (EK == E_Q || EK == E_UP) ss += epi_apply<EK>(P, row, cbase + bj * 128 + n * 16, acc[ai][bj][m][n] * rs);
                     else ss += epi_apply<EK>(P, row, cbase + bj * 128 + n * 16, acc[ai][bj][m][n]);
                 }
-            if constexpr (EK == E_OUT || EK == E_MO) {
+            if constexpr (EK == E_OUT || EK == E_MO || EK == E_DOWN) {
                 ss += __shfl_xor(ss, 16); ss += __shfl_xor(ss, 32);
-                if (fq == 0) unsafeAtomicAdd((float*)(P->ws + (EK == E_OUT ? W_SS1 : W_SS2)) + row, ss);
+                if (fq == 0) unsafeAtomicAdd((float*)(P->ws + (EK == E_OUT ? W_SS1 : EK == E_MO ? W_SS2 : W_SS3)) + row, ss);
             }
         }
 }
@@ -426,16 +423,22 @@
             for (int ni = 0; ni < 4; ++ni) acc[mi][ni] = (f32x4){0.f, 0.f, 0.f, 0.f};
         const bf16_t* ap = Ab + (size_t)fr * cfg.lda + wid * kw + fq * 8;
         const bf16_t* bp = Bb + (size_t)fr * cfg.ldb + wid * kw + fq * 8;
-        for (int ks = 0; ks < nks; ++ks) {
-            bf16x8 a[2], b[4];
-#pragma unroll
-            for (int mi = 0; mi < 2; ++mi) a[mi] = *(const bf16x8*)(ap + (size_t)mi * 16 * cfg.lda + ks * 32);
-#pragma unroll
-            for (int ni = 0; ni < 4; ++ni) b[ni] = *(const bf16x8*)(bp + (size_t)ni * 16 * cfg.ldb + ks * 32);
-#pragma unroll
-            for (int mi = 0; mi < 2; ++mi)
-#pragma unroll
-                for (int ni = 0; ni < 4; ++ni) acc[mi][ni] = __builtin_amdgcn_mfma_f32_16x16x32_bf16(b[ni], a[mi], acc[mi][ni], 0, 0, 0);
+        for (int ks0 = 0; ks0 < nks; ks0 += 4) {
+            bf16x8 a[4][2], b[4][4];
+#pragma unroll
+            for (int q = 0; q < 4; ++q) {
+                const bool ok = ks0 + q < nks;
+#pragma unroll
+                for (int mi = 0; mi < 2; ++mi) { bf16x8 z = {0, 0, 0, 0, 0, 0, 0, 0}; if (ok) z = *(const bf16x8*)(ap + (size_t)mi * 16 * cfg.lda + (ks0 + q) * 32); a[q][mi] = z; }
+#pragma unroll
+                for (int ni = 0; ni < 4; ++ni) { bf16x8 z = {0, 0, 0, 0, 0, 0, 0, 0}; if (ok) z = *(const bf16x8*)(bp + (size_t)ni * 16 * cfg.ldb + (ks0 + q) * 32); b[q][ni] = z; }
+            }
+#pragma unroll
+            for (int q = 0; q < 4; ++q)
+#pragma unroll
+                for (int mi = 0; mi < 2; ++mi)
+#pragma unroll
+                    for (int ni = 0; ni < 4; ++ni) acc[mi][ni] = __builtin_amdgcn_mfma_f32_16x16x32_bf16(b[q][ni], a[q][mi], acc[mi][ni], 0, 0, 0);
         }
         float* red = (float*)shm_g;
 #pragma unroll
@@ -449,9 +452,9 @@
 #pragma unroll
             for (int w = 1; w < 8; ++w) v += *(const f32x4*)(red + w * 2048 + r * 64 + c);
             float ss = epi_apply_rt(P, cfg.ekind, row0 + r, col0 + c, v);
-            if (cfg.ekind == E_OUT || cfg.ekind == E_MO) {
+            if (cfg.ekind == E_OUT || cfg.ekind == E_MO || cfg.ekind == E_DOWN) {
                 ss += __shfl_xor(ss, 1); ss += __shfl_xor(ss, 2); ss += __shfl_xor(ss, 4); ss += __shfl_xor(ss, 8);
-                if ((tid & 15) == 0) unsafeAtomicAdd((float*)(P->ws + (cfg.ekind == E_OUT ? W_SS1 : W_SS2)) + row0 + r, ss);
+                if ((tid & 15) == 0) unsafeAtomicAdd((float*)(P->ws + (cfg.ekind == E_OUT ? W_SS1 : cfg.ekind == E_MO ? W_SS2 : W_SS3)) + row0 + r, ss);
             }
         }
         __syncthreads();
@@ -475,7 +478,7 @@
     const int wid = tid >> 6, lane = tid & 63;
     float* tile = (float*)shm;
     float* wdt = (float*)(shm + 32768);
-    for (int i = blk * NTHR + tid; i < 2 * TT; i += nblk * NTHR) ((float*)(P->ws + W_SS1))[i] = 0.f;
+    for (int i = blk * NTHR + tid; i < 3 * TT; i += nblk * NTHR) ((float*)(P->ws + W_SS1))[i] = 0.f;
     for (int i = tid; i < 1024 * 16; i += NTHR) { const int k = i >> 4, hd = i & 15; wdt[hd * 1024 + k] = P->w_in[(size_t)k * 3600 + 2560 + hd]; }
     __syncthreads();
     char* ws = P->ws;
@@ -552,9 +555,13 @@
 #pragma unroll
                 for (int e = 0; e < 8; ++e) { h0[e] = 0.f; h1[e] = 0.f; h2[e] = 0.f; }
             }
-#pragma unroll 4
-            for (int j = 0; j < len; ++j) {
-                float x3[8], y[8]; unpack8(ld8(proj2 + (size_t)(t0 + j) * 2560 + c0), x3);
+            u32x4 rx[16];
+#pragma unroll
+            for (int j = 0; j < 16; ++j) { if (j < len) rx[j] = ld8(proj2 + (size_t)(t0 + j) * 2560 + c0); }
+#pragma unroll
+            for (int j = 0; j < 16; ++j) {
+                if (j < len) {
+                float x3[8], y[8]; unpack8(rx[j], x3);
 #pragma unroll
                 for (int e = 0; e < 8; ++e) { const float v = bs[e] + w0[e] * h0[e] + w1[e] * h1[e] + w2[e] * h2[e] + w3[e] * x3[e]; y[e] = silu_f(v); }
                 *(u32x4*)(xact + (size_t)(t0 + j) * 1536 + c0) = pack8(y);
@@ -566,6 +573,7 @@
                         for (int e = 0; e < 8; ++e) o[e] = x3[e]; } }
 #pragma unroll
                 for (int e = 0; e < 8; ++e) { h0[e] = h1[e]; h1[e] = h2[e]; h2[e] = x3[e]; }
+                }
             }
         } else {
             const int c0 = (cg - 192) * 8; const int win = 2 << (c0 >> 8);
@@ -587,8 +595,13 @@
 #pragma unroll
                     for (int e = 0; e < 8; ++e) sum[e] += v[e]; }
             }
-            for (int j = 0; j < len; ++j) {
-                float v[8], o8[8]; unpack8(ld8(vp + (size_t)(t0 + j) * 2560), v);
+            u32x4 rp[16];
+#pragma unroll
+            for (int j = 0; j < 16; ++j) { if (j < len) rp[j] = ld8(vp + (size_t)(t0 + j) * 2560); }
+#pragma unroll
+            for (int j = 0; j < 16; ++j) {
+                if (j >= len) continue;
+                float v[8], o8[8]; unpack8(rp[j], v);
                 const int tl = tl0 + j;
                 const float inv = 1.0f / (float)(samp ? win : (tl + 1 < win ? tl + 1 : win));
 #pragma unroll
@@ -749,47 +762,65 @@
         for (int j = 0; j < 4; ++j) so[(size_t)(pt * 16 + fq * 4 + j) * 128 + w * 16 + fr] = Hacc[pt][j];
 }
 
-__device__ __forceinline__ void ssd_sample(PP P, int item, const int tid) {
-    const int b = item >> 4, hd = item & 15, g = hd >> 3;
+template <int NI>
+__device__ __forceinline__ void ssd_sample(PP P, int item0, int istride, const int tid) {
     const int p = tid >> 3, n0 = (tid & 7) * 16;
-    const float a = -expf(P->a_log[hd]);
-    const float Dh = P->ssm_d[hd];
     char* ws = P->ws;
     const bf16_t* xact = (const bf16_t*)(ws + W_XACT);
     const float* dtb = (const float*)(ws + W_DT);
     bf16_t* ybuf = (bf16_t*)(ws + W_Y);
-    const size_t sidx = ((size_t)(b * 16 + hd) * 64 + p) * 128 + n0;
-    float h[16];
-#pragma unroll
-    for (int i = 0; i < 4; ++i) { const f32x4 v = *(const f32x4*)(P->state_ssm + sidx + i * 4); h[i * 4] = v[0]; h[i * 4 + 1] = v[1]; h[i * 4 + 2] = v[2]; h[i * 4 + 3] = v[3]; }
-#pragma unroll
-    for (int i = 0; i < 4; ++i) {
-        const int t = TP + b * 4 + i;
-        const float xv = bf2f(xact[(size_t)t * 1536 + hd * 64 + p]);
-        const float dtv = dtb[(size_t)t * 16 + hd];
-        const float dA = __expf(dtv * a), dx = dtv * xv;
-        float Bv[16], Cv[16];
-        { float t8[8]; unpack8(ld8(xact + (size_t)t * 1536 + 1024 + g * 128 + n0), t8);
-#pragma unroll
-          for (int e = 0; e < 8; ++e) Bv[e] = t8[e];
-          unpack8(ld8(xact + (size_t)t * 1536 + 1024 + g * 128 + n0 + 8), t8);
-#pragma unroll
-          for (int e = 0; e < 8; ++e) Bv[8 + e] = t8[e];
-          unpack8(ld8(xact + (size_t)t * 1536 + 1280 + g * 128 + n0), t8);
-#pragma unroll
-          for (int e = 0; e < 8; ++e) Cv[e] = t8[e];
-          unpack8(ld8(xact + (size_t)t * 1536 + 1280 + g * 128 + n0 + 8), t8);
-#pragma unroll
-          for (int e = 0; e < 8; ++e) Cv[8 + e] = t8[e]; }
-        float part = 0.f;
-#pragma unroll
-        for (int e = 0; e < 16; ++e) { h[e] = h[e] * dA + dx * Bv[e]; part += h[e] * Cv[e]; }
-        part += __shfl_xor(part, 1); part += __shfl_xor(part, 2); part += __shfl_xor(part, 4);
-        if ((tid & 7) == 0) ybuf[(size_t)t * 1024 + hd * 64 + p] = f2bf(part + Dh * xv);
-    }
-    float* so = P->out + O_SSMS + sidx;
-#pragma unroll
-    for (int i = 0; i < 4; ++i) *(f32x4*)(so + i * 4) = (f32x4){h[i * 4], h[i * 4 + 1], h[i * 4 + 2], h[i * 4 + 3]};
+    f32x4 hs[NI][4]; u32x4 rb[NI][4][2], rc[NI][4][2]; float xv[NI][4], dtv[NI][4];
+#pragma unroll
+    for (int q = 0; q < NI; ++q) {
+        const int item = item0 + q * istride, b = item >> 4, hd = item & 15, g = hd >> 3;
+        const size_t sidx = ((size_t)(b * 16 + hd) * 64 + p) * 128 + n0;
+#pragma unroll
+        for (int i = 0; i < 4; ++i) hs[q][i] = __builtin_nontemporal_load((const f32x4*)(P->state_ssm + sidx + i * 4));
+#pragma unroll
+        for (int i = 0; i < 4; ++i) {
+            const int t = TP + b * 4 + i;
+            xv[q][i] = bf2f(xact[(size_t)t * 1536 + hd * 64 + p]);
+            dtv[q][i] = dtb[(size_t)t * 16 + hd];
+            rb[q][i][0] = ld8(xact + (size_t)t * 1536 + 1024 + g * 128 + n0); rb[q][i][1] = ld8(xact + (size_t)t * 1536 + 1024 + g * 128 + n0 + 8);
+            rc[q][i][0] = ld8(xact + (size_t)t * 1536 + 1280 + g * 128 + n0); rc[q][i][1] = ld8(xact + (size_t)t * 1536 + 1280 + g * 128 + n0 + 8);
+        }
+    }
+#pragma unroll
+    for (int q = 0; q < NI; ++q) {
+        const int item = item0 + q * istride, b = item >> 4, hd = item & 15;
+        const float a = -expf(P->a_log[hd]);
+        const float Dh = P->ssm_d[hd];
+        const size_t sidx = ((size_t)(b * 16 + hd) * 64 + p) * 128 + n0;
+        float h[16];
+#pragma unroll
+        for (int i = 0; i < 4; ++i) { h[i * 4] = hs[q][i][0]; h[i * 4 + 1] = hs[q][i][1]; h[i * 4 + 2] = hs[q][i][2]; h[i * 4 + 3] = hs[q][i][3]; }
+#pragma unroll
+        for (int i = 0; i < 4; ++i) {
+            const int t = TP + b * 4 + i;
+            const float dA = __expf(dtv[q][i] * a), dx = dtv[q][i] * xv[q][i];
+            float Bv[16], Cv[16];
+            { float t8[8]; unpack8(rb[q][i][0], t8);
+#pragma unroll
+              for (int e = 0; e < 8; ++e) Bv[e] = t8[e];
+              unpack8(rb[q][i][1], t8);
+#pragma unroll
+              for (int e = 0; e < 8; ++e) Bv[8 + e] = t8[e];
+              unpack8(rc[q][i][0], t8);
+#pragma unroll
+              for (int e = 0; e < 8; ++e) Cv[e] = t8[e];
+              unpack8(rc[q][i][1], t8);
+#pragma unroll
+              for (int e = 0; e < 8; ++e) Cv[8 + e] = t8[e]; }
+            float part = 0.f;
+#pragma unroll
+            for (int e = 0; e < 16; ++e) { h[e] = h[e] * dA + dx * Bv[e]; part += h[e] * Cv[e]; }
+            part += __shfl_xor(part, 1); part += __shfl_xor(part, 2); part += __shfl_xor(part, 4);
+            if ((tid & 7) == 0) ybuf[(size_t)t * 1024 + hd * 64 + p] = f2bf(part + Dh * xv[q][i]);
+        }
+        float* so = P->out + O_SSMS + sidx;
+#pragma unroll
+        for (int i = 0; i < 4; ++i) __builtin_nontemporal_store((f32x4){h[i * 4], h[i * 4 + 1], h[i * 4 + 2], h[i * 4 + 3]}, (f32x4*)(so + i * 4));
+    }
 }
 
 __device__ __forceinline__ void phase_gatednorm(PP P, int gw, int nw, const int tid) {
@@ -824,20 +855,24 @@
 __device__ __forceinline__ void phase_norm(PP P, const float* gain, bool final_out, int gw, int nw, const int tid) {
     const int lane = tid & 63;
     char* ws = P->ws;
-    const float* xres = (const float*)(ws + W_XRES);
-    for (int row = gw; row < TT; row += nw) {
-        f32x4 xv[4]; float ss = 0.f;
-#pragma unroll
-        for (int j = 0; j < 4; ++j) { xv[j] = *(const f32x4*)(xres + (size_t)row * 1024 + j * 256 + lane * 4); ss += xv[j][0] * xv[j][0] + xv[j][1] * xv[j][1] + xv[j][2] * xv[j][2] + xv[j][3] * xv[j][3]; }
-        ss = wave_sum(ss);
-        const float rstd = rsqrtf(ss * (1.0f / 1024.0f) + EPS);
-#pragma unroll
-        for (int j = 0; j < 4; ++j) {
-            const f32x4 g4 = *(const f32x4*)(gain + j * 256 + lane * 4);
-            const f32x4 y = xv[j] * rstd * g4;
-            if (final_out) *(f32x4*)(P->out + O_YP + (size_t)row * 1024 + j * 256 + lane * 4) = y;
-            else { u32x2 o; o.x = pk2(y[0], y[1]); o.y = pk2(y[2], y[3]); *(u32x2*)((bf16_t*)(ws + W_H) + (size_t)row * 1024 + j * 256 + lane * 4) = o; }
-        }
+    const bf16_t* hb = (const bf16_t*)(ws + W_H);
+    const float* ss3 = (const float*)(ws + W_SS3);
+    for (int row0 = gw; row0 < TT; row0 += 4 * nw) {
+        u32x2 xv[4][4]; float sq[4];
+#pragma unroll
+        for (int r = 0; r < 4; ++r) { const int row = row0 + r * nw; if (row < TT) { sq[r] = ss3[row];
+#pragma unroll
+            for (int j = 0; j < 4; ++j) xv[r][j] = *(const u32x2*)(hb + (size_t)row * 1024 + j * 256 + lane * 4); } }
+#pragma unroll
+        for (int r = 0; r < 4; ++r) { const int row = row0 + r * nw; if (row < TT) {
+            const float rstd = rsqrtf(sq[r] * (1.0f / 1024.0f) + EPS);
+#pragma unroll
+            for (int j = 0; j < 4; ++j) {
+                const f32x4 g4 = *(const f32x4*)(gain + j * 256 + lane * 4);
+                const f32x4 x = (f32x4){bflo(xv[r][j].x), bfhi(xv[r][j].x), bflo(xv[r][j].y), bfhi(xv[r][j].y)};
+                __builtin_nontemporal_store(x * rstd * g4, (f32x4*)(P->out + O_YP + (size_t)row * 1024 + j * 256 + lane * 4));
+            }
+        } }
     }
 }
 
@@ -848,6 +883,10 @@
     const bf16_t* qb = (const bf16_t*)(ws + W_Q);
     float* sc = (float*)shm;
     float* part = (float*)(shm + 4096);
+    const float* vp = P->cache_v + ((size_t)(b * 256 + w * 32) * 4 + hh) * 256 + lane * 4;
+    f32x4 v0[16], v1[16];
+#pragma unroll
+    for (int mm = 0; mm < 16; ++mm) v0[mm] = __builtin_nontemporal_load((const f32x4*)(vp + (size_t)mm * 1024));
     bf16x8 qf[8];
 #pragma unroll
     for (int kk = 0; kk < 8; ++kk) {
@@ -859,11 +898,13 @@
     for (int mt = 0; mt < 2; ++mt) {
         const int key = w * 32 + mt * 16 + fr;
         const float* kp = P->cache_k + ((size_t)(b * 256 + key) * 4 + hh) * 256 + fq * 8;
+        f32x4 k0[8], k1[8];
+#pragma unroll
+        for (int kk = 0; kk < 8; ++kk) { k0[kk] = __builtin_nontemporal_load((const f32x4*)(kp + kk * 32)); k1[kk] = __builtin_nontemporal_load((const f32x4*)(kp + kk * 32 + 4)); }
         f32x4 acc = (f32x4){0.f, 0.f, 0.f, 0.f};
 #pragma unroll
         for (int kk = 0; kk < 8; ++kk) {
-            const f32x4 k0 = *(const f32x4*)(kp + kk * 32), k1 = *(const f32x4*)(kp + kk * 32 + 4);
-            u32x4 pk; pk.x = pk2(k0[0], k0[1]); pk.y = pk2(k0[2], k0[3]); pk.z = pk2(k1[0], k1[1]); pk.w = pk2(k1[2], k1[3]);
+            u32x4 pk; pk.x = pk2(k0[kk][0], k0[kk][1]); pk.y = pk2(k0[kk][2], k0[kk][3]); pk.z = pk2(k1[kk][0], k1[kk][1]); pk.w = pk2(k1[kk][2], k1[kk][3]);
             acc = __builtin_amdgcn_mfma_f32_16x16x32_bf16(qf[kk], __builtin_bit_cast(bf16x8, pk), acc, 0, 0, 0);
         }
         if (fq == 0) {
@@ -871,7 +912,9 @@
             for (int j = 0; j < 4; ++j) sc[j * 256 + w * 32 + mt * 16 + fr] = acc[j];
         }
     }
-    __syncthreads();
+    LDS_BARRIER();
+#pragma unroll
+    for (int mm = 0; mm < 16; ++mm) v1[mm] = __builtin_nontemporal_load((const f32x4*)(vp + (size_t)(16 + mm) * 1024));
     if (w < 4) {
         f32x4 s = *(const f32x4*)(sc + w * 256 + lane * 4);
         float m = fmaxf(fmaxf(s[0], s[1]), fmaxf(s[2], s[3])); m = wave_max(m);
@@ -880,22 +923,25 @@
         const float inv = 1.0f / su;
         *(f32x4*)(sc + w * 256 + lane * 4) = s * inv;
     }
-    __syncthreads();
+    LDS_BARRIER();
     {
         f32x4 o[4];
 #pragma unroll
         for (int i = 0; i < 4; ++i) o[i] = (f32x4){0.f, 0.f, 0.f, 0.f};
-        const float* vp = P->cache_v + ((size_t)(b * 256 + w * 32) * 4 + hh) * 256 + lane * 4;
-#pragma unroll 8
-        for (int mm = 0; mm < 32; ++mm) {
-            const f32x4 v = *(const f32x4*)(vp + (size_t)mm * 1024);
-#pragma unroll
-            for (int i = 0; i < 4; ++i) o[i] += sc[i * 256 + w * 32 + mm] * v;
+#pragma unroll
+        for (int mm = 0; mm < 16; ++mm) {
+#pragma unroll
+            for (int i = 0; i < 4; ++i) o[i] += sc[i * 256 + w * 32 + mm] * v0[mm];
+        }
+#pragma unroll
+        for (int mm = 0; mm < 16; ++mm) {
+#pragma unroll
+            for (int i = 0; i < 4; ++i) o[i] += sc[i * 256 + w * 32 + 16 + mm] * v1[mm];
         }
 #pragma unroll
         for (int i = 0; i < 4; ++i) *(f32x4*)(part + (w * 4 + i) * 256 + lane * 4) = o[i];
     }
-    __syncthreads();
+    LDS_BARRIER();
     {
         const int i = tid >> 7, d2 = (tid & 127) * 2;
         float s0 = 0.f, s1 = 0.f;
@@ -903,7 +949,7 @@
         for (int ww = 0; ww < 8; ++ww) { s0 += part[(ww * 4 + i) * 256 + d2]; s1 += part[(ww * 4 + i) * 256 + d2 + 1]; }
         *(unsigned*)((bf16_t*)(ws + W_O) + (size_t)(TP + b * 4 + i) * 1024 + hh * 256 + d2) = pk2(s0, s1);
     }
-    __syncthreads();
+    LDS_BARRIER();
 }
 
 __device__ __forceinline__ void phase_ffnconv(PP P, int gtid, int nthreads) {
@@ -936,10 +982,17 @@
 #pragma unroll
             for (int e = 0; e < 8; ++e) { hg0[e] = 0.f; hg1[e] = 0.f; hv0[e] = 0.f; hv1[e] = 0.f; }
         }
-#pragma unroll 4
-        for (int j = 0; j < len; ++j) {
+        for (int jb = 0; jb < len; jb += 8) {
+        u32x4 rg[8], rv[8];
+        const bf16_t* ub = u + (size_t)(t0 + jb) * 5632 + cgc;
+#pragma unroll
+        for (int jj = 0; jj < 8; ++jj) { if (jb + jj < len) { rg[jj] = ld8(ub + (size_t)jj * 5632); rv[jj] = ld8(ub + (size_t)jj * 5632 + 2816); } }
+#pragma unroll
+        for (int jj = 0; jj < 8; ++jj) {
+            const int j = jb + jj;
+            if (j < len) {
             float ug[8], uv[8], o8[8];
-            unpack8(ld8(u + (size_t)(t0 + j) * 5632 + cgc), ug); unpack8(ld8(u + (size_t)(t0 + j) * 5632 + cvc), uv);
+            unpack8(rg[jj], ug); unpack8(rv[jj], uv);
 #pragma unroll
             for (int e = 0; e < 8; ++e) {
                 const float gc = bg[e] + wg0[e] * hg0[e] + wg1[e] * hg1[e] + wg2[e] * ug[e];
@@ -956,6 +1009,8 @@
             }
 #pragma unroll
             for (int e = 0; e < 8; ++e) { hg0[e] = hg1[e]; hg1[e] = ug[e]; hv0[e] = hv1[e]; hv1[e] = uv[e]; }
+            }
+        }
         }
     }
 }
@@ -1045,7 +1100,7 @@
 #if PHASE_MASK & 8
         case 3:
             for (int r3 = 0; r3 < (PROBE3 == 1 ? 2 : 1); ++r3) { for (int it = blk; it < 256; it += nblk) ssd_prompt(P, it, shm, tid); }
-            for (int r3 = 0; r3 < (PROBE3 == 2 ? 2 : 1); ++r3) { for (int it = blk; it < 2048; it += nblk) ssd_sample(P, it, tid); }
+            for (int r3 = 0; r3 < (PROBE3 == 2 ? 2 : 1); ++r3) { int it = blk; for (; it + nblk < 2048; it += 2 * nblk) ssd_sample<2>(P, it, nblk, tid); for (; it < 2048; it += nblk) ssd_sample<1>(P, it, nblk, tid); }
             break;
 #endif
 #if PHASE_MASK & 16
@@ -1065,7 +1120,7 @@
         if (ph == 1 || ph == 3 || ph == 5 || ph == 7 || ph == 8 || ph == 9 || ph == 10 || ph == 12 || ph == 14) gemm_phase(P, ph, shm, lb, blk, nblk, tid);
 #endif
 #if PHASE_MASK & 256
-        if (ph == 9) { for (int it = blk; it < 512; it += nblk) attn_sample(P, it, shm, tid); }
+        if (ph == 9) { for (int r3 = 0; r3 < (PROBE3 == 3 ? 2 : 1); ++r3) { for (int it = blk; it < 512; it += nblk) attn_sample(P, it, shm, tid); } }
 #endif
         }
         if (ph + 1 < Pin.ph_hi && ph != 8) xcd_barrier((unsigned*)(Pin.ws + W_BAR), bst, threadIdx.x);
```
